# Kernel optimization log

Measured on AMD Instinct MI355X. Metric: run time of the kernel, lower is better.

Reference implementation:

```python
"""One post-norm (DeepNorm) hybrid decoder layer: a macaron pair of half-step SwiGLU FFNs
surrounding a Griffin-style gated merge of three parallel token mixers.

Branches, all reading the same post-normalised residual stream and fed by one combined
input projection:
  A. multi-head latent attention (low-rank compressed q and kv, decoupled shared rotary key)
  B. forgetting attention (FoX): causal softmax with a data-dependent cumulative log-forget bias
  C. cross-attention into BATCH x 256 memory tokens

Inputs:  x (BATCH, SEQ, D_MODEL) f32, mem (BATCH, 256, D_MODEL) f32, positions (BATCH, SEQ) int32,
         per-layer parameters stacked along a leading DEPTH axis.
Output:  (BATCH, SEQ, D_MODEL)
"""
import jax, jax.numpy as jnp
from jax import lax
import numpy as np

D_MODEL = 1024
BATCH = 4
SEQ = 8192
DEPTH = 1

MEM_LEN = 256
MLA_HEADS = 8
MLA_NOPE_DIM = 64
MLA_ROPE_DIM = 32
MLA_V_DIM = 64
MLA_Q_LORA = 384
MLA_KV_LORA = 256
FOX_HEADS = 8
FOX_HEAD_DIM = 64
MEM_HEADS = 4
MEM_HEAD_DIM = 128
N_BRANCHES = 3
D_FF = 2816
BLOCK_Q = 128
ROPE_THETA = 10000.0
LN_EPS = 1e-5
RMS_EPS = 1e-6
DEEPNORM_ALPHA = (2.0 * DEPTH) ** 0.25
DEEPNORM_BETA = (8.0 * DEPTH) ** -0.25
MLA_W = MLA_HEADS * MLA_V_DIM
FOX_W = FOX_HEADS * FOX_HEAD_DIM
MEM_W = MEM_HEADS * MEM_HEAD_DIM
IN_COLS = MLA_Q_LORA + MLA_KV_LORA + MLA_ROPE_DIM + 3 * FOX_W + FOX_HEADS + MEM_W + N_BRANCHES * D_MODEL


def layer_norm(x, g, b):
    xf = x.astype(jnp.float32)
    mu = jnp.mean(xf, axis=-1, keepdims=True)
    var = jnp.mean(jnp.square(xf - mu), axis=-1, keepdims=True)
    y = (xf - mu) * lax.rsqrt(var + LN_EPS)
    return (y * g.astype(jnp.float32) + b.astype(jnp.float32)).astype(x.dtype)


def rms_norm(x, g):
    xf = x.astype(jnp.float32)
    y = xf * lax.rsqrt(jnp.mean(jnp.square(xf), axis=-1, keepdims=True) + RMS_EPS)
    return (y * g.astype(jnp.float32)).astype(x.dtype)


def apply_rope(x, positions):
    half = x.shape[-1] // 2
    inv_freq = ROPE_THETA ** (-jnp.arange(half, dtype=jnp.float32) / half)
    ang = positions.astype(jnp.float32)[..., None] * inv_freq
    cos = jnp.cos(ang)[:, :, None, :].astype(x.dtype)
    sin = jnp.sin(ang)[:, :, None, :].astype(x.dtype)
    x1, x2 = x[..., :half], x[..., half:]
    return jnp.concatenate([x1 * cos - x2 * sin, x2 * cos + x1 * sin], axis=-1)


def swiglu_ffn(x, w_in, w_down):
    a, b = jnp.split(x @ w_in, 2, axis=-1)
    return (jax.nn.silu(a) * b) @ w_down


def causal_block_attention(q, k, v, scale, fcum=None):
    """Causal softmax attention swept over BLOCK_Q-query blocks.
    q, k: (B, H, S, Dk); v: (B, H, S, Dv); fcum: optional (B, H, S) float32 cumulative
    log forget gates F, adding F[t] - F[s] = sum_{s<j<=t} log f_j to logit[t, s]."""
    b, h, s, dk = q.shape
    dv = v.shape[-1]
    nb = s // BLOCK_Q
    q_blocks = q.reshape(b, h, nb, BLOCK_Q, dk).transpose(2, 0, 1, 3, 4)
    key_pos = jnp.arange(s)
    xs = (jnp.arange(nb), q_blocks)
    if fcum is not None:
        xs = xs + (fcum.reshape(b, h, nb, BLOCK_Q).transpose(2, 0, 1, 3),)

    def attend_block(blk):
        i, q_i = blk[0], blk[1]
        logits = jnp.einsum('bhqd,bhkd->bhqk', q_i, k, preferred_element_type=jnp.float32) * scale
        if fcum is not None:
            logits = logits + (blk[2][..., :, None] - fcum[..., None, :])
        q_pos = i * BLOCK_Q + jnp.arange(BLOCK_Q)
        causal = key_pos[None, :] <= q_pos[:, None]
        logits = jnp.where(causal, logits, -jnp.inf)
        p = jax.nn.softmax(logits, axis=-1)
        return jnp.einsum('bhqk,bhkd->bhqd', p.astype(v.dtype), v)

    out = lax.map(attend_block, xs)
    return out.transpose(1, 2, 0, 3, 4).reshape(b, h, s, dv)


def hybrid_mixer(h, mem, positions, w_in, b_gate, mla_q_norm, mla_w_uq, mla_kv_norm, mla_w_ukv,
                 fox_b_f, mem_w_kv, w_br_mla, w_br_fox, w_br_mem, w_out):
    B, S, _ = h.shape
    sizes = (MLA_Q_LORA, MLA_KV_LORA, MLA_ROPE_DIM, FOX_W, FOX_W, FOX_W, FOX_HEADS, MEM_W)
    splits = np.cumsum(sizes).tolist()
    proj = h @ w_in
    c_q, c_kv, k_pe, fq, fk, fv, f_logit, mq, gates = jnp.split(proj, splits, axis=-1)

    q = (rms_norm(c_q, mla_q_norm) @ mla_w_uq).reshape(B, S, MLA_HEADS, MLA_NOPE_DIM + MLA_ROPE_DIM)
    q = jnp.concatenate([q[..., :MLA_NOPE_DIM], apply_rope(q[..., MLA_NOPE_DIM:], positions)], axis=-1)
    kv = (rms_norm(c_kv, mla_kv_norm) @ mla_w_ukv).reshape(B, S, MLA_HEADS, MLA_NOPE_DIM + MLA_V_DIM)
    k_nope, v_mla = kv[..., :MLA_NOPE_DIM], kv[..., MLA_NOPE_DIM:]
    k_rope = apply_rope(k_pe[:, :, None, :], positions)
    k = jnp.concatenate([k_nope, jnp.broadcast_to(k_rope, (B, S, MLA_HEADS, MLA_ROPE_DIM))], axis=-1)
    o_mla = causal_block_attention(q.transpose(0, 2, 1, 3), k.transpose(0, 2, 1, 3),
                                   v_mla.transpose(0, 2, 1, 3),
                                   (MLA_NOPE_DIM + MLA_ROPE_DIM) ** -0.5)
    o_mla = o_mla.transpose(0, 2, 1, 3).reshape(B, S, MLA_W)

    log_f = jax.nn.log_sigmoid((f_logit + fox_b_f).astype(jnp.float32))
    fcum = jnp.cumsum(log_f, axis=1).transpose(0, 2, 1)
    to_heads = lambda t: t.reshape(B, S, FOX_HEADS, FOX_HEAD_DIM).transpose(0, 2, 1, 3)
    o_fox = causal_block_attention(to_heads(fq), to_heads(fk), to_heads(fv),
                                   FOX_HEAD_DIM ** -0.5, fcum)
    o_fox = o_fox.transpose(0, 2, 1, 3).reshape(B, S, FOX_W)

    mk, mv = jnp.split(mem @ mem_w_kv, 2, axis=-1)
    mk = mk.reshape(B, MEM_LEN, MEM_HEADS, MEM_HEAD_DIM)
    mv = mv.reshape(B, MEM_LEN, MEM_HEADS, MEM_HEAD_DIM)
    mqh = mq.reshape(B, S, MEM_HEADS, MEM_HEAD_DIM)
    m_logits = jnp.einsum('bshd,bmhd->bhsm', mqh, mk, preferred_element_type=jnp.float32) * MEM_HEAD_DIM ** -0.5
    m_p = jax.nn.softmax(m_logits, axis=-1).astype(mv.dtype)
    o_mem = jnp.einsum('bhsm,bmhd->bshd', m_p, mv).reshape(B, S, MEM_W)

    g = jax.nn.sigmoid(gates + b_gate).reshape(B, S, N_BRANCHES, D_MODEL)
    merged = (g[:, :, 0] * (o_mla @ w_br_mla)
              + g[:, :, 1] * (o_fox @ w_br_fox)
              + g[:, :, 2] * (o_mem @ w_br_mem))
    return merged @ w_out


def setup_inputs(seed: int = 0) -> dict:
    key = jax.random.key(seed)
    ks = jax.random.split(key, 32)
    L = DEPTH

    def nrm(k, shape, scale):
        return jax.random.normal(k, shape, jnp.float32) * scale

    x = nrm(ks[0], (BATCH, SEQ, D_MODEL), 1.0)
    mem = nrm(ks[1], (BATCH, MEM_LEN, D_MODEL), 1.0)
    start = jax.random.randint(ks[2], (BATCH, 1), 0, 1024, dtype=jnp.int32)
    positions = (start + jnp.arange(SEQ, dtype=jnp.int32)[None, :]).astype(jnp.int32)
    return {
        "x": x,
        "mem": mem,
        "positions": positions,
        "ln1_g": 1.0 + nrm(ks[3], (L, D_MODEL), 0.02),
        "ln1_b": nrm(ks[4], (L, D_MODEL), 0.02),
        "ffn1_w_in": nrm(ks[5], (L, D_MODEL, 2 * D_FF), D_MODEL ** -0.5),
        "ffn1_w_down": nrm(ks[6], (L, D_FF, D_MODEL), D_FF ** -0.5 * DEEPNORM_BETA),
        "w_in": nrm(ks[7], (L, D_MODEL, IN_COLS), D_MODEL ** -0.5),
        "b_gate": nrm(ks[8], (L, N_BRANCHES * D_MODEL), 0.01),
        "mla_q_norm": 1.0 + nrm(ks[9], (L, MLA_Q_LORA), 0.02),
        "mla_w_uq": nrm(ks[10], (L, MLA_Q_LORA, MLA_HEADS * (MLA_NOPE_DIM + MLA_ROPE_DIM)), MLA_Q_LORA ** -0.5),
        "mla_kv_norm": 1.0 + nrm(ks[11], (L, MLA_KV_LORA), 0.02),
        "mla_w_ukv": nrm(ks[12], (L, MLA_KV_LORA, MLA_HEADS * (MLA_NOPE_DIM + MLA_V_DIM)), MLA_KV_LORA ** -0.5),
        "fox_b_f": 2.0 + nrm(ks[13], (L, FOX_HEADS), 0.5),
        "mem_w_kv": nrm(ks[14], (L, D_MODEL, 2 * MEM_W), D_MODEL ** -0.5),
        "w_br_mla": nrm(ks[15], (L, MLA_W, D_MODEL), MLA_W ** -0.5),
        "w_br_fox": nrm(ks[16], (L, FOX_W, D_MODEL), FOX_W ** -0.5),
        "w_br_mem": nrm(ks[17], (L, MEM_W, D_MODEL), MEM_W ** -0.5),
        "w_out": nrm(ks[18], (L, D_MODEL, D_MODEL), D_MODEL ** -0.5 * DEEPNORM_BETA),
        "ln2_g": 1.0 + nrm(ks[19], (L, D_MODEL), 0.02),
        "ln2_b": nrm(ks[20], (L, D_MODEL), 0.02),
        "ffn2_w_in": nrm(ks[21], (L, D_MODEL, 2 * D_FF), D_MODEL ** -0.5),
        "ffn2_w_down": nrm(ks[22], (L, D_FF, D_MODEL), D_FF ** -0.5 * DEEPNORM_BETA),
        "ln3_g": 1.0 + nrm(ks[23], (L, D_MODEL), 0.02),
        "ln3_b": nrm(ks[24], (L, D_MODEL), 0.02),
    }


def reference(x, mem, positions, ln1_g, ln1_b, ffn1_w_in, ffn1_w_down, w_in, b_gate,
              mla_q_norm, mla_w_uq, mla_kv_norm, mla_w_ukv, fox_b_f, mem_w_kv,
              w_br_mla, w_br_fox, w_br_mem, w_out, ln2_g, ln2_b,
              ffn2_w_in, ffn2_w_down, ln3_g, ln3_b):
    for l in range(DEPTH):
        x = layer_norm(DEEPNORM_ALPHA * x + 0.5 * swiglu_ffn(x, ffn1_w_in[l], ffn1_w_down[l]),
                       ln1_g[l], ln1_b[l])
        mix = hybrid_mixer(x, mem, positions, w_in[l], b_gate[l], mla_q_norm[l], mla_w_uq[l],
                           mla_kv_norm[l], mla_w_ukv[l], fox_b_f[l], mem_w_kv[l],
                           w_br_mla[l], w_br_fox[l], w_br_mem[l], w_out[l])
        x = layer_norm(DEEPNORM_ALPHA * x + mix, ln2_g[l], ln2_b[l])
        x = layer_norm(DEEPNORM_ALPHA * x + 0.5 * swiglu_ffn(x, ffn2_w_in[l], ffn2_w_down[l]),
                       ln3_g[l], ln3_b[l])
    return x
```

## Files before the change

kernel.hip:

```cpp
#include <hip/hip_runtime.h>
#include <hip/hip_cooperative_groups.h>
#include <cstdio>
#include <cstdint>
#include <cmath>
namespace cg = cooperative_groups;
namespace pg8 {
#define PG8_LAS __attribute__((address_space(3)))
typedef unsigned short bf16_t;
typedef short bf16x8 __attribute__((ext_vector_type(8)));
typedef float f32x4 __attribute__((ext_vector_type(4)));
typedef unsigned u32x4 __attribute__((ext_vector_type(4)));
constexpr int BM = 256, BK = 64, HALF = 128, HTB = HALF * BK * 2  , STAGE_BYTES = 8 * HTB, NXCD = 8, WGM = 8;

__host__ __device__ __forceinline__ int lds_byte(int r, int c) { const int st = (r >> 4) * 2 + (c >> 5), rr = r & 15, cc = c & 31, ob = rr * 64 + cc * 2; return st * 1024 + (ob ^ (((ob >> 9) & 1) << 5)); }
__host__ __device__ __forceinline__ void stage_rc(int b, int& R, int& C) { const int st = b / 1024, sb = b % 1024, swz = sb ^ (((sb >> 9) & 1) << 5); R = (st >> 1) * 16 + swz / 64; C = (st & 1) * 32 + (swz % 64) / 2; }
__host__ __device__ __forceinline__ int perm32(int rho) { const int n = rho >> 4, i = rho & 15; return 8 * (i >> 2) + 4 * n + (i & 3); }

struct Unit { int pm, pn, am, bn, seg; };
struct Gemm { const bf16_t* A; const bf16_t* Bt; int M, N, K; };

struct StaticOrder {
    int nM, nN, nwg, G, c;
    __host__ __device__ void init(int M, int N, int G_, int c_) { nM = M / BM; nN = N / BM; nwg = nM * nN; G = G_; c = c_; }
    __host__ __device__ bool next(int i, Unit& u) const {
        const long L = (long)i * G + c; if (L >= nwg) return false;
        int wgid = (int)L; { const int q = nwg / NXCD, r = nwg % NXCD, xcd = wgid % NXCD, off = wgid / NXCD; wgid = (xcd < r ? xcd * (q + 1) : r * (q + 1) + (xcd - r) * q) + off; }
        const int nig = WGM * nN, gid = wgid / nig, fm = gid * WGM, gsz = (nM - fm) < WGM ? (nM - fm) : WGM;
        u.pm = fm + ((wgid % nig) % gsz); u.pn = (wgid % nig) / gsz; u.am = u.pm; u.bn = u.pn; u.seg = 0; return true;
    }
};

__device__ __forceinline__ unsigned cvt_pk_bf16(float lo, float hi) { unsigned r; asm volatile("v_cvt_pk_bf16_f32 %0, %1, %2" : "=v"(r) : "v"(lo), "v"(hi)); return r; }
typedef float f32x2 __attribute__((ext_vector_type(2)));
template <class Epi, class Sched, bool ALIGN_EPI = false, bool SP2 = true>
__device__ __forceinline__ void gemm_phase(PG8_LAS unsigned char* lds, const Gemm g, const Sched& S, const Epi& E) {
    int tid_ = threadIdx.x; asm volatile("" : "+v"(tid_));
    const int tid = tid_, wid = __builtin_amdgcn_readfirstlane(tid >> 6), lane = tid & 63, wr = wid >> 2, wc = wid & 3, fr = lane & 15, fq = lane >> 4;
    const int K = g.K, nt = K / BK;
    unsigned voffA[2], voffB[2];
#pragma unroll
    for (int i = 0; i < 2; ++i) { int R, C; stage_rc(tid * 16 + i * 8192, R, C); const int Rb = Epi::PERM ? ((R & ~31) + perm32(R & 31)) : R;
        voffA[i] = (unsigned)(R * K + C) * 2u; voffB[i] = (unsigned)(Rb * K + C) * 2u; }
    const size_t kstep = (size_t)(BK * 2);
    const size_t hstep = (size_t)HALF * K * 2;
    const size_t tstep = 2 * hstep;
    const unsigned ldsw = (unsigned)wid * 1024u;
    const int aoff = lds_byte(wr * 64 + fr, fq * 8), boff = lds_byte(wc * 32 + fr, fq * 8);
#define PG8_SA(b, h) (((b) * 2 + (h)) * HTB)
#define PG8_SB(b, h) ((4 + (b) * 2 + (h)) * HTB)
#define PG8_STAGE(bufoff, gbase, voff) do { _Pragma("unroll") for (int _i = 0; _i < 2; ++_i) \
        __builtin_amdgcn_global_load_lds((const unsigned*)((const char*)(gbase) + (voff)[_i]), (PG8_LAS unsigned*)(lds + (bufoff) + ldsw + _i * 8192), 16, 0, 0); } while (0)
#define PG8_LDA(dst, b, h) do { _Pragma("unroll") for (int m = 0; m < 4; ++m) _Pragma("unroll") for (int k = 0; k < 2; ++k) dst[m][k] = *(const PG8_LAS bf16x8*)(lds + PG8_SA(b, h) + aoff + m * 2048 + k * 1024); } while (0)
#define PG8_LDB(dst, b, h) do { _Pragma("unroll") for (int n = 0; n < 2; ++n) _Pragma("unroll") for (int k = 0; k < 2; ++k) dst[n][k] = *(const PG8_LAS bf16x8*)(lds + PG8_SB(b, h) + boff + n * 2048 + k * 1024); } while (0)
#define PG8_MMA(ai, bj, At, Bt) do { __builtin_amdgcn_s_setprio(1); _Pragma("unroll") for (int m = 0; m < 4; ++m) _Pragma("unroll") for (int n = 0; n < 2; ++n) _Pragma("unroll") for (int k = 0; k < 2; ++k) \
        acc[ai][bj][m][n] = __builtin_amdgcn_mfma_f32_16x16x32_bf16(Bt[n][k], At[m][k], acc[ai][bj][m][n], 0, 0, 0); __builtin_amdgcn_s_setprio(0); } while (0)
#define PG8_WAIT_V(n) asm volatile("s_waitcnt vmcnt(" #n ")" ::: "memory")
#define PG8_WAIT_L(n) asm volatile("s_waitcnt lgkmcnt(" #n ")" ::: "memory")
#define PG8_BAR __builtin_amdgcn_s_barrier()
#define PG8_SCHED __builtin_amdgcn_sched_barrier(0)
    Unit cur, nxt; int ui = 0;
    if (!S.next(0, cur)) return;
    f32x4 acc[2][2][4][2];
#pragma unroll
    for (int a = 0; a < 2; ++a)
#pragma unroll
        for (int b = 0; b < 2; ++b)
#pragma unroll
            for (int m = 0; m < 4; ++m)
#pragma unroll
                for (int n = 0; n < 2; ++n) acc[a][b][m][n] = (f32x4){0.f, 0.f, 0.f, 0.f};
    bf16x8 At[4][2], B0[2][2], B1[2][2];
    const char* cA = (const char*)g.A + (size_t)cur.am * tstep; const char* cB = (const char*)g.Bt + (size_t)cur.bn * tstep;
    if constexpr (SP2) {
        PG8_STAGE(PG8_SB(0, 0), cB, voffB); PG8_STAGE(PG8_SB(0, 1), cB + hstep, voffB); PG8_STAGE(PG8_SA(0, 0), cA, voffA); PG8_STAGE(PG8_SA(0, 1), cA + hstep, voffA);
        if (wr == 1) PG8_BAR;
        PG8_WAIT_V(2); PG8_BAR;
        PG8_STAGE(PG8_SB(1, 0), cB + kstep, voffB); PG8_STAGE(PG8_SA(1, 0), cA + kstep, voffA); PG8_STAGE(PG8_SB(1, 1), cB + hstep + kstep, voffB);
        PG8_WAIT_V(6); PG8_BAR;
    } else {
        PG8_STAGE(PG8_SB(0, 0), cB, voffB); PG8_STAGE(PG8_SA(0, 0), cA, voffA); PG8_STAGE(PG8_SB(0, 1), cB + hstep, voffB); PG8_STAGE(PG8_SA(0, 1), cA + hstep, voffA);
        if (wr == 1) PG8_BAR;
        PG8_WAIT_V(4); PG8_BAR;
        PG8_STAGE(PG8_SB(1, 0), cB + kstep, voffB); PG8_STAGE(PG8_SA(1, 0), cA + kstep, voffA); PG8_STAGE(PG8_SB(1, 1), cB + hstep + kstep, voffB);
        PG8_WAIT_V(6); PG8_BAR;
    }
    for (;;) {
        const bool has_next = S.next(ui + 1, nxt);
        const char* nA = has_next ? (const char*)g.A + (size_t)nxt.am * tstep : cA; const char* nB = has_next ? (const char*)g.Bt + (size_t)nxt.bn * tstep : cB;
#pragma nounroll
        for (int t = 0; t < nt; t += 2) {
            const bool last = (t == nt - 2);
            const char* a1 = cA + (size_t)(t + 1) * kstep;
            const char* a2 = last ? nA : cA + (size_t)(t + 2) * kstep; const char* b2 = last ? nB : cB + (size_t)(t + 2) * kstep;
            const char* a3 = a2 + kstep; const char* b3 = b2 + kstep;
            if constexpr (SP2) {
            PG8_LDB(B0, 0, 0); PG8_LDB(B1, 0, 1); PG8_SCHED; PG8_LDA(At, 0, 0); PG8_STAGE(PG8_SA(1, 1), a1 + hstep, voffA);
            PG8_WAIT_V(8); PG8_WAIT_L(0); PG8_BAR; PG8_MMA(0, 0, At, B0); PG8_MMA(0, 1, At, B1); PG8_BAR; PG8_SCHED;
            PG8_LDA(At, 0, 1); PG8_STAGE(PG8_SB(0, 0), b2, voffB); PG8_STAGE(PG8_SB(0, 1), b2 + hstep, voffB); PG8_STAGE(PG8_SA(0, 0), a2, voffA);
            PG8_WAIT_V(8); PG8_WAIT_L(0); PG8_BAR; PG8_MMA(1, 0, At, B0); PG8_MMA(1, 1, At, B1); PG8_BAR; PG8_SCHED;
            PG8_LDB(B0, 1, 0); PG8_LDB(B1, 1, 1); PG8_SCHED; PG8_LDA(At, 1, 0); PG8_STAGE(PG8_SA(0, 1), a2 + hstep, voffA);
            PG8_WAIT_V(8); PG8_WAIT_L(0); PG8_BAR; PG8_MMA(0, 0, At, B0); PG8_MMA(0, 1, At, B1); PG8_BAR; PG8_SCHED;
            PG8_LDA(At, 1, 1); PG8_STAGE(PG8_SB(1, 0), b3, voffB); PG8_STAGE(PG8_SB(1, 1), b3 + hstep, voffB); PG8_STAGE(PG8_SA(1, 0), a3, voffA);
            PG8_WAIT_V(8); PG8_WAIT_L(0); PG8_BAR; PG8_MMA(1, 0, At, B0); PG8_MMA(1, 1, At, B1); PG8_BAR; PG8_SCHED;
            } else {
            PG8_LDB(B0, 0, 0); PG8_SCHED; PG8_LDA(At, 0, 0); PG8_STAGE(PG8_SA(1, 1), a1 + hstep, voffA);
            PG8_WAIT_L(8); PG8_BAR; PG8_WAIT_L(0); PG8_MMA(0, 0, At, B0); PG8_BAR; PG8_SCHED;
            PG8_LDB(B1, 0, 1); PG8_STAGE(PG8_SB(0, 0), b2, voffB);
            PG8_BAR; PG8_WAIT_L(0); PG8_MMA(0, 1, At, B1); PG8_BAR;
            PG8_LDA(At, 0, 1); PG8_STAGE(PG8_SA(0, 0), a2, voffA);
            PG8_BAR; PG8_WAIT_L(0); PG8_MMA(1, 0, At, B0); PG8_BAR; PG8_SCHED;
            PG8_STAGE(PG8_SB(0, 1), b2 + hstep, voffB);
            PG8_WAIT_V(6); PG8_BAR; PG8_MMA(1, 1, At, B1); PG8_BAR;
            PG8_LDB(B0, 1, 0); PG8_SCHED; PG8_LDA(At, 1, 0); PG8_STAGE(PG8_SA(0, 1), a2 + hstep, voffA);
            PG8_WAIT_L(8); PG8_BAR; PG8_WAIT_L(0); PG8_MMA(0, 0, At, B0); PG8_BAR; PG8_SCHED;
            PG8_LDB(B1, 1, 1); PG8_STAGE(PG8_SB(1, 0), b3, voffB);
            PG8_BAR; PG8_WAIT_L(0); PG8_MMA(0, 1, At, B1); PG8_BAR;
            PG8_LDA(At, 1, 1); PG8_STAGE(PG8_SA(1, 0), a3, voffA);
            PG8_BAR; PG8_WAIT_L(0); PG8_MMA(1, 0, At, B0); PG8_BAR; PG8_SCHED;
            PG8_STAGE(PG8_SB(1, 1), b3 + hstep, voffB);
            PG8_WAIT_V(6); PG8_BAR; PG8_MMA(1, 1, At, B1); PG8_BAR;
            }
        }
        if constexpr (ALIGN_EPI) { if (wr == 0) PG8_BAR; }
        E(acc, cur, wr, wc, fr, fq);
        if (!has_next) break;
        if (!Epi::keep(cur)) {
#pragma unroll
        for (int a = 0; a < 2; ++a)
#pragma unroll
            for (int b = 0; b < 2; ++b)
#pragma unroll
                for (int m = 0; m < 4; ++m)
#pragma unroll
                    for (int n = 0; n < 2; ++n) acc[a][b][m][n] = (f32x4){0.f, 0.f, 0.f, 0.f};
        }
        cur = nxt; cA = nA; cB = nB; ++ui;
        if constexpr (ALIGN_EPI) { if (wr == 1) PG8_BAR; }
    }
    PG8_WAIT_V(0);
    if constexpr (!ALIGN_EPI) { if (wr == 0) PG8_BAR; }
    PG8_BAR;
#undef PG8_SA
#undef PG8_SB
#undef PG8_STAGE
#undef PG8_LDA
#undef PG8_LDB
#undef PG8_MMA
#undef PG8_WAIT_V
#undef PG8_WAIT_L
#undef PG8_BAR
#undef PG8_SCHED
}

struct SegOrder {
    StaticOrder b; int nseg, aM, bN;
    __device__ void init(int M, int N, int G_, int c_, int nseg_) { b.init(M, N, G_, c_); nseg = nseg_; aM = M / BM; bN = N / BM; }
    __device__ bool next(int i, Unit& u) const { if (!b.next(i / nseg, u)) return false; const int s = i % nseg; u.seg = s; u.am = u.pm + s * aM; u.bn = u.pn + s * bN; return true; }
};

constexpr float LOG2E = 1.4426950408889634f;
__device__ __forceinline__ float sigm(float x) { return __builtin_amdgcn_rcpf(1.f + __expf(-x)); }
__device__ __forceinline__ u32x4 pack8(const f32x4 v0, const f32x4 v1) { u32x4 w; w.x = cvt_pk_bf16(v0[0], v0[1]); w.y = cvt_pk_bf16(v0[2], v0[3]); w.z = cvt_pk_bf16(v1[0], v1[1]); w.w = cvt_pk_bf16(v1[2], v1[3]); return w; }
__device__ __forceinline__ void unpack8(const u32x4 w, f32x4& v0, f32x4& v1) {
    v0[0] = __uint_as_float(w.x << 16); v0[1] = __uint_as_float(w.x & 0xffff0000u); v0[2] = __uint_as_float(w.y << 16); v0[3] = __uint_as_float(w.y & 0xffff0000u);
    v1[0] = __uint_as_float(w.z << 16); v1[1] = __uint_as_float(w.z & 0xffff0000u); v1[2] = __uint_as_float(w.w << 16); v1[3] = __uint_as_float(w.w & 0xffff0000u); }

struct EpiPlain {
    static constexpr bool PERM = true; static __device__ __forceinline__ bool keep(const Unit&) { return false; }
    bf16_t* O; int ldc; float sc;
    __device__ __forceinline__ void operator()(f32x4 (&acc)[2][2][4][2], const Unit& u, int wr, int wc, int fr, int fq) const {
        const int row0 = u.pm * BM + wr * 64 + fr, col0 = u.pn * BM + wc * 32 + 8 * fq;
#pragma unroll
        for (int ai = 0; ai < 2; ++ai)
#pragma unroll
            for (int m = 0; m < 4; ++m) { bf16_t* rowp = O + (size_t)(row0 + ai * HALF + m * 16) * ldc + col0;
#pragma unroll
                for (int bj = 0; bj < 2; ++bj) *(u32x4*)(rowp + bj * HALF) = pack8(acc[ai][bj][m][0] * sc, acc[ai][bj][m][1] * sc); }
    }
};
struct EpiSwiglu {
    static constexpr bool PERM = true; static __device__ __forceinline__ bool keep(const Unit&) { return false; }
    bf16_t* H; int ldh;
    __device__ __forceinline__ void operator()(f32x4 (&acc)[2][2][4][2], const Unit& u, int wr, int wc, int fr, int fq) const {
        const int row0 = u.pm * BM + wr * 64 + fr, col0 = u.pn * HALF + wc * 32 + 8 * fq;
#pragma unroll
        for (int ai = 0; ai < 2; ++ai)
#pragma unroll
            for (int m = 0; m < 4; ++m) {
                f32x4 v0, v1;
#pragma unroll
                for (int i = 0; i < 4; ++i) { const float a0 = acc[ai][0][m][0][i], a1 = acc[ai][0][m][1][i];
                    v0[i] = a0 * sigm(a0) * acc[ai][1][m][0][i]; v1[i] = a1 * sigm(a1) * acc[ai][1][m][1][i]; }
                *(u32x4*)(H + (size_t)(row0 + ai * HALF + m * 16) * ldh + col0) = pack8(v0, v1); }
    }
};
struct EpiRes {
    static constexpr bool PERM = false; static __device__ __forceinline__ bool keep(const Unit&) { return false; }
    const float* res; float* out; float alpha, beta;
    __device__ __forceinline__ void operator()(f32x4 (&acc)[2][2][4][2], const Unit& u, int wr, int wc, int fr, int fq) const {
        const int row0 = u.pm * BM + wr * 64 + fr, col0 = u.pn * BM + wc * 32 + 4 * fq;
#pragma unroll
        for (int ai = 0; ai < 2; ++ai)
#pragma unroll
            for (int m = 0; m < 4; ++m) { const size_t off = (size_t)(row0 + ai * HALF + m * 16) * 1024 + col0;
#pragma unroll
                for (int bj = 0; bj < 2; ++bj)
#pragma unroll
                    for (int n = 0; n < 2; ++n) { const f32x4 r = *(const f32x4*)(res + off + bj * HALF + n * 16); *(f32x4*)(out + off + bj * HALF + n * 16) = r * alpha + acc[ai][bj][m][n] * beta; } }
    }
};
struct EpiProj {
    static constexpr bool PERM = true; static __device__ __forceinline__ bool keep(const Unit&) { return false; }
    bf16_t *G, *FQ, *FK, *FV, *MQ, *CQ, *CKV; float* SIDE; const float* bgate;
    __device__ __forceinline__ void operator()(f32x4 (&acc)[2][2][4][2], const Unit& u, int wr, int wc, int fr, int fq) const {
        const int row0 = u.pm * BM + wr * 64 + fr, pn = u.pn;
#pragma unroll
        for (int bj = 0; bj < 2; ++bj) {
            const int col = pn * BM + bj * HALF + wc * 32 + 8 * fq;
            bf16_t* base; int ld, dcol; float sc = 1.f; bool gate = false;
            if (pn < 12) { base = G; ld = 3072; dcol = col; gate = true; }
            else if (pn < 14) { const int c = col - 3072; base = FQ; ld = 768; dcol = (c >> 6) * 96 + (c & 63); sc = 0.125f * LOG2E; }
            else if (pn < 16) { const int c = col - 3584; base = FK; ld = 640; dcol = (c >> 6) * 80 + (c & 63); }
            else if (pn < 18) { base = FV; ld = 512; dcol = col - 4096; }
            else if (pn < 20) { base = MQ; ld = 768; dcol = col - 4608; sc = 0.08838834764831845f * LOG2E; }
            else { const int bc = col - 5120;
                if (bc < 384) { base = CQ; ld = 384; dcol = bc; } else if (bc < 640) { base = CKV; ld = 256; dcol = bc - 384; } else { base = nullptr; ld = 0; dcol = bc; } }
            f32x4 b0 = (f32x4){0.f, 0.f, 0.f, 0.f}, b1 = b0;
            if (gate) { b0 = *(const f32x4*)(bgate + col); b1 = *(const f32x4*)(bgate + col + 4); }
            const bool side = (pn == 22) && (bj == 1) && (wc == 0 || (wc == 1 && fq == 0));
#pragma unroll
            for (int ai = 0; ai < 2; ++ai)
#pragma unroll
                for (int m = 0; m < 4; ++m) { const size_t row = (size_t)(row0 + ai * HALF + m * 16);
                    f32x4 v0 = acc[ai][bj][m][0], v1 = acc[ai][bj][m][1];
                    if (gate) {
#pragma unroll
                        for (int i = 0; i < 4; ++i) { v0[i] = sigm(v0[i] + b0[i]); v1[i] = sigm(v1[i] + b1[i]); } }
                    else { v0 = v0 * sc; v1 = v1 * sc; }
                    if (base) *(u32x4*)(base + row * ld + dcol) = pack8(v0, v1);
                    if (side) { float* sp = SIDE + row * 40 + (dcol - 640); *(f32x4*)sp = v0; *(f32x4*)(sp + 4) = v1; } }
        }
    }
};
struct EpiKvup {
    static constexpr bool PERM = true; static __device__ __forceinline__ bool keep(const Unit&) { return false; }
    bf16_t* KN; bf16_t* VM;
    __device__ __forceinline__ void operator()(f32x4 (&acc)[2][2][4][2], const Unit& u, int wr, int wc, int fr, int fq) const {
        const int row0 = u.pm * BM + wr * 64 + fr; bf16_t* base = ((wc < 2) ? KN : VM) + (2 * u.pn) * 64 + (wc & 1) * 32 + 8 * fq;
#pragma unroll
        for (int ai = 0; ai < 2; ++ai)
#pragma unroll
            for (int m = 0; m < 4; ++m) { bf16_t* rowp = base + (size_t)(row0 + ai * HALF + m * 16) * 512;
#pragma unroll
                for (int bj = 0; bj < 2; ++bj) *(u32x4*)(rowp + bj * 64) = pack8(acc[ai][bj][m][0], acc[ai][bj][m][1]); }
    }
};
struct EpiBranch {
    static constexpr bool PERM = true; static __device__ __forceinline__ bool keep(const Unit& u) { return u.seg < 2; }
    const bf16_t* G; bf16_t* MG;
    __device__ __forceinline__ void operator()(f32x4 (&acc)[2][2][4][2], const Unit& u, int wr, int wc, int fr, int fq) const {
        const int row0 = u.pm * BM + wr * 64 + fr, col0 = u.pn * BM + wc * 32 + 8 * fq, seg = u.seg;
#pragma unroll
        for (int ai = 0; ai < 2; ++ai)
#pragma unroll
            for (int m = 0; m < 4; ++m) { const size_t row = (size_t)(row0 + ai * HALF + m * 16);
#pragma unroll
                for (int bj = 0; bj < 2; ++bj) { const int col = col0 + bj * HALF;
                    f32x4 ga0, ga1; unpack8(*(const u32x4*)(G + row * 3072 + seg * 1024 + col), ga0, ga1);
                    if (seg < 2) { f32x4 gb0, gb1; unpack8(*(const u32x4*)(G + row * 3072 + (seg + 1) * 1024 + col), gb0, gb1);
#pragma unroll
                        for (int i = 0; i < 4; ++i) { acc[ai][bj][m][0][i] *= fmaxf(ga0[i], 1e-30f) / fmaxf(gb0[i], 1e-30f); acc[ai][bj][m][1][i] *= fmaxf(ga1[i], 1e-30f) / fmaxf(gb1[i], 1e-30f); } }
                    else { f32x4 v0, v1;
#pragma unroll
                        for (int i = 0; i < 4; ++i) { v0[i] = acc[ai][bj][m][0][i] * fmaxf(ga0[i], 1e-30f); v1[i] = acc[ai][bj][m][1][i] * fmaxf(ga1[i], 1e-30f); }
                        *(u32x4*)(MG + row * 1024 + col) = pack8(v0, v1); } } }
    }
};
}

namespace att {
using pg8::bf16_t;
typedef short bf16x8 __attribute__((ext_vector_type(8)));
typedef short s16x4 __attribute__((ext_vector_type(4)));
typedef float f32x16 __attribute__((ext_vector_type(16)));
typedef unsigned u32x4 __attribute__((ext_vector_type(4)));
typedef unsigned u32x2 __attribute__((ext_vector_type(2)));
typedef float f32x4 __attribute__((ext_vector_type(4)));
#define ATT_LAS __attribute__((address_space(3)))
struct Args {
    const bf16_t* Q; int qp;
    const bf16_t* KA; int kap;
    const bf16_t* KB; int kbp;
    const bf16_t* V; int vp;
    bf16_t* O; int op;
    const float* RC; const float* RSN;
    const float* F2; float kmax;
};
__device__ __forceinline__ unsigned cvtpk(float lo, float hi) { unsigned r; asm volatile("v_cvt_pk_bf16_f32 %0, %1, %2" : "=v"(r) : "v"(lo), "v"(hi)); return r; }
__device__ __forceinline__ s16x4 vtr(const ATT_LAS unsigned char* p) { return __builtin_bit_cast(s16x4, __builtin_amdgcn_ds_read_tr16_b64_v4i16((ATT_LAS s16x4*)p)); }

template <int DKC, int DVB, bool CAUSAL, bool ROPE, int RG, bool PRUNE>
__device__ __forceinline__ void attn_unit(const Args a, long qrow0, long krow0, int q0, int NT, ATT_LAS unsigned char* lds) {
    int tid_ = threadIdx.x; asm volatile("" : "+v"(tid_));
    const int tid = tid_, lane = tid & 63, r32 = lane & 31, hi = lane >> 5;
    const int wid = __builtin_amdgcn_readfirstlane(tid >> 6);
    constexpr int KSLOT = DKC * 2048, VSLOT = DVB * 4096, NKC = 2 * DKC, KL = (NKC + 7) / 8, VL = (DVB * 4 + 7) / 8;
    ATT_LAS unsigned char* Kb = lds; ATT_LAS unsigned char* Vb = lds + 2 * KSLOT;
    const int wrow = wid * 32 * RG;
    bf16x8 qr[RG][DKC];
#pragma unroll
    for (int g = 0; g < RG; ++g) {
        const bf16_t* qrow = a.Q + (size_t)(qrow0 + wrow + g * 32 + r32) * a.qp + hi * 8;
#pragma unroll
        for (int c = 0; c < DKC; ++c) qr[g][c] = *(const bf16x8*)(qrow + c * 16);
        if constexpr (ROPE) {
            const size_t trow = (size_t)(qrow0 + wrow + g * 32 + r32) * 16 + 8 * hi;
            const f32x4 c0 = *(const f32x4*)(a.RC + trow), c1 = *(const f32x4*)(a.RC + trow + 4), s0 = *(const f32x4*)(a.RSN + trow), s1 = *(const f32x4*)(a.RSN + trow + 4);
            bf16x8 x1 = qr[g][4], x2 = qr[g][5];
#pragma unroll
            for (int j = 0; j < 8; ++j) { const float cc = j < 4 ? c0[j & 3] : c1[j & 3], ss = j < 4 ? s0[j & 3] : s1[j & 3];
                const float a1 = __uint_as_float((unsigned)(unsigned short)x1[j] << 16), a2 = __uint_as_float((unsigned)(unsigned short)x2[j] << 16);
                const float r1 = a1 * cc - a2 * ss, r2 = a2 * cc + a1 * ss;
                x1[j] = (short)(cvtpk(r1, 0.f) & 0xffffu); x2[j] = (short)(cvtpk(r2, 0.f) & 0xffffu); }
            qr[g][4] = x1; qr[g][5] = x2;
        }
    }
#define ATT_DMA(t, buf) do { const size_t kr_ = (size_t)(krow0 + 64 * (t)); \
    _Pragma("unroll") for (int j = 0; j < KL; ++j) { const int c8 = wid + 8 * j; if (c8 < NKC) { \
        const bf16_t* src = (c8 < 8) ? (a.KA + (kr_ + lane) * a.kap + c8 * 8) : (a.KB + (kr_ + lane) * a.kbp + (c8 - 8) * 8); \
        __builtin_amdgcn_global_load_lds((const unsigned*)src, (ATT_LAS unsigned*)(Kb + (buf) * KSLOT + c8 * 1024), 16, 0, 0); } } \
    _Pragma("unroll") for (int j = 0; j < VL; ++j) { const int pc = wid + 8 * j; if (pc < DVB * 4) { \
        __builtin_amdgcn_global_load_lds((const unsigned*)(a.V + (kr_ + 16 * (pc & 3) + (lane >> 2)) * a.vp + 32 * (pc >> 2) + (lane & 3) * 8), (ATT_LAS unsigned*)(Vb + (buf) * VSLOT + pc * 1024), 16, 0, 0); } } } while (0)
    float ub[RG]; bool gdone[RG]; bool wdone = false;
    ATT_LAS unsigned* cnt = (ATT_LAS unsigned*)(lds + 2 * KSLOT + 2 * VSLOT);
    if constexpr (PRUNE) {
#pragma unroll
        for (int g = 0; g < RG; ++g) { float nq = 0.f;
#pragma unroll
            for (int c = 0; c < 4; ++c)
#pragma unroll
                for (int j = 0; j < 8; ++j) { const float v = __uint_as_float((unsigned)(unsigned short)qr[g][c][j] << 16); nq += v * v; }
            nq += __shfl_xor(nq, 32);
            ub[g] = sqrtf(nq) * a.kmax + 2.f + a.F2[q0 + wrow + g * 32 + r32]; gdone[g] = false; }
        if (tid == 0) cnt[0] = 0u;
    }
    ATT_DMA(PRUNE ? NT - 1 : 0, 0);
    asm volatile("s_waitcnt vmcnt(0)" ::: "memory");
    __syncthreads();
    f32x16 o[RG][DVB];
    float mrun[RG], lrun[RG];
#pragma unroll
    for (int g = 0; g < RG; ++g) { mrun[g] = -1e30f; lrun[g] = 0.f;
#pragma unroll
        for (int d = 0; d < DVB; ++d)
#pragma unroll
            for (int r = 0; r < 16; ++r) o[g][d][r] = 0.f; }
    const int koff = hi * 1024 + r32 * 16;
    const int voff = ((lane >> 4) & 1) * 32 + (lane & 3) * 8 + (4 * hi + ((lane & 15) >> 2)) * 64;
    const int qw0 = q0 + wrow;
    for (int it = 0; it < NT; ++it) {
        const int t = PRUNE ? NT - 1 - it : it, buf = it & 1;
        if constexpr (PRUNE) { if (tid == 0) cnt[(it + 1) % 3] = 0u; }
        if (it + 1 < NT) ATT_DMA(PRUNE ? t - 1 : t + 1, buf ^ 1);
        const bool active = (!CAUSAL || (64 * t <= qw0 + 32 * RG - 1)) && !(PRUNE && wdone);
        if (active) {
            f32x16 s0[RG], s1[RG];
#pragma unroll
            for (int g = 0; g < RG; ++g)
#pragma unroll
                for (int r = 0; r < 16; ++r) { s0[g][r] = 0.f; s1[g][r] = 0.f; }
            const ATT_LAS unsigned char* kp = Kb + buf * KSLOT + koff;
#pragma unroll
            for (int c = 0; c < DKC; ++c) {
                const bf16x8 k0 = *(const ATT_LAS bf16x8*)(kp + c * 2048), k1 = *(const ATT_LAS bf16x8*)(kp + c * 2048 + 512);
#pragma unroll
                for (int g = 0; g < RG; ++g) {
                    s0[g] = __builtin_amdgcn_mfma_f32_32x32x16_bf16(k0, qr[g][c], s0[g], 0, 0, 0);
                    s1[g] = __builtin_amdgcn_mfma_f32_32x32x16_bf16(k1, qr[g][c], s1[g], 0, 0, 0);
                }
            }
            u32x4 pw[RG][4];
#pragma unroll
            for (int g = 0; g < RG; ++g) {
                if (CAUSAL && (64 * t + 63 > qw0 + 32 * g)) {
                    const int kb = 64 * t + 4 * hi, qpos = qw0 + 32 * g + r32;
#pragma unroll
                    for (int r = 0; r < 16; ++r) { const int kv = kb + (r & 3) + 8 * (r >> 2); if (kv > qpos) s0[g][r] = -INFINITY; if (kv + 32 > qpos) s1[g][r] = -INFINITY; }
                }
                float rm = __builtin_fmaxf(s0[g][0], s1[g][0]);
#pragma unroll
                for (int r = 1; r < 16; ++r) rm = __builtin_fmaxf(__builtin_fmaxf(rm, s0[g][r]), s1[g][r]);
                rm = __builtin_fmaxf(rm, __shfl_xor(rm, 32));
                const float mn = __builtin_fmaxf(mrun[g], rm);
                if (__builtin_amdgcn_ballot_w64(mn > mrun[g]) != 0ull) {
                    const float alpha = __builtin_amdgcn_exp2f(mrun[g] - mn);
                    lrun[g] *= alpha;
#pragma unroll
                    for (int d = 0; d < DVB; ++d)
#pragma unroll
                        for (int r = 0; r < 16; ++r) o[g][d][r] *= alpha;
                    mrun[g] = mn;
                }
                float sum = 0.f;
#pragma unroll
                for (int r = 0; r < 16; ++r) { s0[g][r] = __builtin_amdgcn_exp2f(s0[g][r] - mn); s1[g][r] = __builtin_amdgcn_exp2f(s1[g][r] - mn); sum += s0[g][r] + s1[g][r]; }
                lrun[g] += sum;
                if constexpr (PRUNE) { if (t > 0) { const float f2e = a.F2[64 * t - 1];
                    if (__builtin_amdgcn_ballot_w64((ub[g] - f2e - mrun[g]) < -40.f) == ~0ull) gdone[g] = true; } }
#pragma unroll
                for (int i = 0; i < 4; ++i) { pw[g][0][i] = cvtpk(s0[g][2 * i], s0[g][2 * i + 1]); pw[g][1][i] = cvtpk(s0[g][8 + 2 * i], s0[g][9 + 2 * i]);
                    pw[g][2][i] = cvtpk(s1[g][2 * i], s1[g][2 * i + 1]); pw[g][3][i] = cvtpk(s1[g][8 + 2 * i], s1[g][9 + 2 * i]); }
            }
            const ATT_LAS unsigned char* vpp = Vb + buf * VSLOT + voff;
#pragma unroll
            for (int d = 0; d < DVB; ++d)
#pragma unroll
                for (int ks = 0; ks < 4; ++ks) {
                    const s16x4 lo = vtr(vpp + d * 4096 + ks * 1024), hh = vtr(vpp + d * 4096 + ks * 1024 + 512);
                    const bf16x8 vf = (bf16x8){lo[0], lo[1], lo[2], lo[3], hh[0], hh[1], hh[2], hh[3]};
#pragma unroll
                    for (int g = 0; g < RG; ++g) o[g][d] = __builtin_amdgcn_mfma_f32_32x32x16_bf16(vf, __builtin_bit_cast(bf16x8, pw[g][ks]), o[g][d], 0, 0, 0);
                }
        }
        if constexpr (PRUNE) { bool all = true;
#pragma unroll
            for (int g = 0; g < RG; ++g) all = all && gdone[g];
            wdone = wdone || all;
            if (wdone && lane == 0) __hip_atomic_fetch_add(cnt + (it % 3), 1u, __ATOMIC_RELAXED, __HIP_MEMORY_SCOPE_WORKGROUP); }
        asm volatile("s_waitcnt vmcnt(0) lgkmcnt(0)" ::: "memory");
        __syncthreads();
        if constexpr (PRUNE) { if (((volatile ATT_LAS unsigned*)cnt)[it % 3] == 8u) break; }
    }
    if constexpr (PRUNE) __syncthreads();
#pragma unroll
    for (int g = 0; g < RG; ++g) {
        const float lt = lrun[g] + __shfl_xor(lrun[g], 32);
        const float inv = 1.f / lt;
        bf16_t* orow = a.O + (size_t)(qrow0 + wrow + g * 32 + r32) * a.op + 4 * hi;
#pragma unroll
        for (int d = 0; d < DVB; ++d)
#pragma unroll
            for (int gg = 0; gg < 4; ++gg) { u32x2 w; w.x = cvtpk(o[g][d][4 * gg] * inv, o[g][d][4 * gg + 1] * inv); w.y = cvtpk(o[g][d][4 * gg + 2] * inv, o[g][d][4 * gg + 3] * inv);
                *(u32x2*)(orow + 32 * d + 8 * gg) = w; }
    }
#undef ATT_DMA
}
}

using pg8::bf16_t; using pg8::f32x4; using pg8::u32x4;
#define LAS __attribute__((address_space(3)))
constexpr int NB = 4, S = 8192, T = NB * S, D = 1024, FF = 2816, NPROJ = 5888, NWAVES = 8;
constexpr float ALPHA = 1.189207115002721f;
constexpr size_t MiB = 1u << 20;
constexpr size_t WS_RS = 2 * MiB;
constexpr size_t WS_RC = 3 * MiB;
constexpr size_t WS_RSN = 5 * MiB;
constexpr size_t WS_SIDE = 7 * MiB;
constexpr size_t WS_MEMB = 12 * MiB;
constexpr size_t WS_MEMKV = 14 * MiB;
constexpr size_t WS_WIN = 16 * MiB;
constexpr size_t WS_WUQ = 28 * MiB;
constexpr size_t WS_WUKV = 29 * MiB;
constexpr size_t WS_WMKV = 30 * MiB;
constexpr size_t WS_KR = 32 * MiB;
constexpr size_t WS_XB = 34 * MiB;
constexpr size_t WS_QM = 34 * MiB;
constexpr size_t WS_WBR = 82 * MiB;
constexpr size_t WS_WOUT = 87 * MiB;
constexpr size_t WS_H = 98 * MiB;
constexpr size_t WS_G = 98 * MiB;
constexpr size_t WS_SLOT0 = 290 * MiB;
constexpr size_t WS_FQ = 338 * MiB;
constexpr size_t WS_MQ = 386 * MiB;
constexpr size_t WS_FK = 434 * MiB;
constexpr size_t WS_FV = 474 * MiB;
constexpr size_t WS_KN = 434 * MiB;
constexpr size_t WS_VM = 466 * MiB;
constexpr size_t WS_MG = 434 * MiB;
constexpr size_t WS_WA = 480 * MiB;
constexpr size_t WS_WD = 491 * MiB;
constexpr size_t WS_END = 512 * MiB;
static_assert(WS_FV + (size_t)T * 512 * 2 <= WS_END && WS_WD + (size_t)1024 * 2816 * 2 <= WS_END && WS_FQ - WS_SLOT0 == (size_t)T * 768 * 2 && WS_MQ - WS_FQ == (size_t)T * 768 * 2, "ws map");
constexpr int LDS_BYTES = 147456;

__device__ __forceinline__ unsigned f2bf(float f) { unsigned u = __builtin_bit_cast(unsigned, f); return (u + 0x7fffu + ((u >> 16) & 1u)) >> 16; }
__device__ __forceinline__ unsigned pk2(float lo, float hi) { return f2bf(lo) | (f2bf(hi) << 16); }
__device__ __forceinline__ float bf2f(unsigned b) { return __uint_as_float(b << 16); }
__device__ __forceinline__ float wave_sum(float v) {
#pragma unroll
    for (int o = 1; o < 64; o <<= 1) v += __shfl_xor(v, o);
    return v;
}
#define LDS_WAIT() asm volatile("s_waitcnt lgkmcnt(0)" ::: "memory")

__device__ __forceinline__ int map_ffn(int c) { return c < FF ? ((c >> 7) << 8) + (c & 127) : (((c - FF) >> 7) << 8) + 128 + ((c - FF) & 127); }
__device__ __forceinline__ int map_win(int c) {
    if (c < 384) return 5120 + c;
    if (c < 640) return 5504 + (c - 384);
    if (c < 672) return 5760 + (c - 640);
    if (c < 1184) return 3072 + (c - 672);
    if (c < 1696) return 3584 + (c - 1184);
    if (c < 2208) return 4096 + (c - 1696);
    if (c < 2216) return 5792 + (c - 2208);
    if (c < 2728) return 4608 + (c - 2216);
    return c - 2728;
}
template <int MODE>
__device__ __forceinline__ void tr_mat(const float* __restrict__ W, int K, int N, const float* __restrict__ ks, bf16_t* WT, int ldt, int kmul, LAS float* scr, int gw, int NGW, int lane) {
    const int nblk = (N + 31) / 32, items = (K / 64) * nblk;
    for (int it = gw; it < items; it += NGW) {
        const int kb = it / nblk, nb = it % nblk, k0 = 64 * kb, n0 = 32 * nb;
        const int nn = n0 + (lane & 31); const bool ok = nn < N;
#pragma unroll 8
        for (int i = 0; i < 32; ++i) { const int kk = 2 * i + (lane >> 5); float v = ok ? W[(size_t)(k0 + kk) * N + nn] : 0.f; if (ks) v *= ks[k0 + kk]; scr[kk * 33 + (lane & 31)] = v; }
        LDS_WAIT(); asm volatile("" ::: "memory");
        const int c = lane & 7, dc = kb * kmul + 8 * c;
#pragma unroll
        for (int j = 0; j < 4; ++j) { const int n = (lane >> 3) + 8 * j, sc = n0 + n;
            if (sc < N) { const LAS float* s = scr + (8 * c) * 33 + n;
                u32x4 o; o.x = pk2(s[0 * 33], s[1 * 33]); o.y = pk2(s[2 * 33], s[3 * 33]); o.z = pk2(s[4 * 33], s[5 * 33]); o.w = pk2(s[6 * 33], s[7 * 33]);
                const int dr = MODE == 1 ? map_ffn(sc) : (MODE == 2 ? map_win(sc) : sc);
                *(u32x4*)(WT + (size_t)dr * ldt + dc) = o; } }
        LDS_WAIT(); asm volatile("" ::: "memory");
    }
}
__device__ __forceinline__ void cvt_copy(const float* __restrict__ src, bf16_t* dst, size_t n, size_t gt, size_t NTH) {
    for (size_t i = gt * 8; i < n; i += NTH * 8) { const f32x4 a = *(const f32x4*)(src + i), b = *(const f32x4*)(src + i + 4);
        u32x4 o; o.x = pk2(a[0], a[1]); o.y = pk2(a[2], a[3]); o.z = pk2(b[0], b[1]); o.w = pk2(b[2], b[3]); *(u32x4*)(dst + i) = o; }
}
__device__ __forceinline__ void ln_row(const float* xrow, const float* __restrict__ g, const float* __restrict__ b, float* outf, bf16_t* outb, int lane) {
    f32x4 v[4]; float s = 0.f;
#pragma unroll
    for (int j = 0; j < 4; ++j) { v[j] = *(const f32x4*)(xrow + 4 * lane + 256 * j); s += (v[j][0] + v[j][1]) + (v[j][2] + v[j][3]); }
    const float mean = wave_sum(s) * (1.f / D); float s2 = 0.f;
#pragma unroll
    for (int j = 0; j < 4; ++j) { v[j] = v[j] - mean; s2 += (v[j][0] * v[j][0] + v[j][1] * v[j][1]) + (v[j][2] * v[j][2] + v[j][3] * v[j][3]); }
    const float rstd = 1.f / sqrtf(wave_sum(s2) * (1.f / D) + 1e-5f);
#pragma unroll
    for (int j = 0; j < 4; ++j) { const f32x4 gg = *(const f32x4*)(g + 4 * lane + 256 * j), bb = *(const f32x4*)(b + 4 * lane + 256 * j);
        const f32x4 y = v[j] * rstd * gg + bb;
        if (outf) *(f32x4*)(outf + 4 * lane + 256 * j) = y;
        if (outb) { unsigned long long w = (unsigned long long)pk2(y[0], y[1]) | ((unsigned long long)pk2(y[2], y[3]) << 32); *(unsigned long long*)(outb + 4 * lane + 256 * j) = w; } }
}

#define XB_TMO      128
#define XB_XCNT(j)  (256  + 64 * (j))
#define XB_XSUB(j)  (1280 + 64 * (j))
#define XB_XGEN(j)  (2304 + 64 * (j))
#define XB_TOP      3328
#define XB_TOPGEN   3392
#define XCD_BAR_WORDS 3456
#define XB_SPIN_CAP (1u << 18)

__device__ __forceinline__ unsigned xb_ld(unsigned* p)              { return __hip_atomic_load(p, __ATOMIC_RELAXED, __HIP_MEMORY_SCOPE_AGENT); }
__device__ __forceinline__ unsigned xb_add(unsigned* p, unsigned v) { return __hip_atomic_fetch_add(p, v, __ATOMIC_RELAXED, __HIP_MEMORY_SCOPE_AGENT); }
__device__ __forceinline__ unsigned xb_xcc_id() { return (unsigned)__builtin_amdgcn_s_getreg((3 << 11) | 20) & 0xFu; }
#define XB_SPIN(cond, bar) do { unsigned _sp = 0; while (cond) { __builtin_amdgcn_s_sleep(1); \
    if ((++_sp & 255u) == 0u) { if (xb_ld(&(bar)[XB_TMO])) break; if (_sp > XB_SPIN_CAP) { atomicAdd(&(bar)[XB_TMO], 1u); break; } } } } while (0)

struct XcdBarrier {
    unsigned* bar; unsigned x;
    volatile LAS unsigned* st;
};

__device__ __forceinline__ XcdBarrier xcd_barrier_post(unsigned* bar, volatile LAS unsigned* st) {
    XcdBarrier b; b.bar = bar; b.x = xb_xcc_id(); b.st = st;
    if (threadIdx.x == 0) (void)xb_add(&bar[XB_XCNT(b.x)], 1u);
    return b;
}
__device__ __forceinline__ void xcd_barrier_complete(unsigned* bar, unsigned x, unsigned& nloc, unsigned& nx) {
    const unsigned G = gridDim.x * gridDim.y * gridDim.z;
    unsigned sum, cnt, mine, sp = 0u;
    for (;;) {
        sum = 0u; cnt = 0u; mine = 0u;
#pragma unroll
        for (unsigned j = 0; j < 16; ++j) { const unsigned c = xb_ld(&bar[XB_XCNT(j)]); sum += c; cnt += (c > 0u) ? 1u : 0u; mine = (j == x) ? c : mine; }
        if (sum == G) break;
        __builtin_amdgcn_s_sleep(1);
        if ((++sp & 255u) == 0u) { if (xb_ld(&bar[XB_TMO])) break; if (sp > XB_SPIN_CAP) { atomicAdd(&bar[XB_TMO], 1u); break; } }
    }
    nloc = mine > 0u ? mine : 1u; nx = cnt > 0u ? cnt : 1u;
}

__device__ __forceinline__ void xcd_barrier(const XcdBarrier& b) {
    asm volatile("s_waitcnt vmcnt(0)" ::: "memory");
    __syncthreads();
    if (threadIdx.x == 0) {
        unsigned* bar = b.bar;
        __builtin_amdgcn_s_waitcnt(0);
        unsigned nloc = b.st[0], nx = b.st[1];
        if (nloc == 0u) { xcd_barrier_complete(bar, b.x, nloc, nx); b.st[0] = nloc; b.st[1] = nx; }
        const unsigned old = xb_add(&bar[XB_XSUB(b.x)], 1u);
        const unsigned gen = old / nloc;
        if (old + 1u == (gen + 1u) * nloc) {
            __builtin_amdgcn_fence(__ATOMIC_RELEASE, "agent");
            asm volatile("s_waitcnt vmcnt(0)" ::: "memory");
            const unsigned og = xb_add(&bar[XB_TOP], 1u);
            const unsigned tg = og / nx;
            if (og + 1u == (tg + 1u) * nx) xb_add(&bar[XB_TOPGEN], 1u);
            else XB_SPIN(xb_ld(&bar[XB_TOPGEN]) == tg, bar);
            __builtin_amdgcn_fence(__ATOMIC_ACQUIRE, "agent");
            xb_add(&bar[XB_XGEN(b.x)], 1u);
            asm volatile("s_waitcnt vmcnt(0)" ::: "memory");
        } else {
            XB_SPIN(xb_ld(&bar[XB_XGEN(b.x)]) == gen, bar);
            __builtin_amdgcn_fence(__ATOMIC_ACQUIRE, "agent");
            asm volatile("s_waitcnt vmcnt(0)" ::: "memory");
        }
    }
    __syncthreads();
}

#ifndef PH_MASK
#define PH_MASK 0xFFFF
#endif
struct Params { const float* in[25]; float* out; unsigned char* ws; };

__global__ void __launch_bounds__(NWAVES * 64) mega_fwd(Params p) {
    extern __shared__ __attribute__((aligned(16))) unsigned char lds_raw[];
    cg::grid_group grid = cg::this_grid();
    LAS unsigned char* lds = (LAS unsigned char*)lds_raw;
    const int tid = threadIdx.x, lane = tid & 63, wave = __builtin_amdgcn_readfirstlane(tid >> 6);
    const int G = gridDim.x, bx = blockIdx.x;
    const int gw = bx * NWAVES + wave, NGW = G * NWAVES;
    const size_t gt = (size_t)bx * (NWAVES * 64) + tid, NTH = (size_t)G * (NWAVES * 64);
    unsigned char* ws = p.ws;
    const float* x = p.in[0]; const float* mem = p.in[1]; const int* positions = (const int*)p.in[2];
    float* R = p.out;
    float* KMAX = (float*)(ws + WS_RS); float* F2T = (float*)(ws + 1 * MiB); float* RC = (float*)(ws + WS_RC); float* RSN = (float*)(ws + WS_RSN); float* SIDE = (float*)(ws + WS_SIDE);
    bf16_t* MEMB = (bf16_t*)(ws + WS_MEMB); bf16_t* MEMKV = (bf16_t*)(ws + WS_MEMKV);
    bf16_t* WIN = (bf16_t*)(ws + WS_WIN); bf16_t* WUQ = (bf16_t*)(ws + WS_WUQ); bf16_t* WUKV = (bf16_t*)(ws + WS_WUKV); bf16_t* WMKV = (bf16_t*)(ws + WS_WMKV);
    bf16_t* KR = (bf16_t*)(ws + WS_KR); bf16_t* XB = (bf16_t*)(ws + WS_XB); bf16_t* QM = (bf16_t*)(ws + WS_QM); bf16_t* WBR = (bf16_t*)(ws + WS_WBR); bf16_t* WOUT = (bf16_t*)(ws + WS_WOUT);
    bf16_t* HB = (bf16_t*)(ws + WS_H); bf16_t* GB = (bf16_t*)(ws + WS_G); bf16_t* SLOT0 = (bf16_t*)(ws + WS_SLOT0); bf16_t* CQ = SLOT0; bf16_t* CKV = SLOT0 + (size_t)T * 384; bf16_t* FQ = (bf16_t*)(ws + WS_FQ); bf16_t* MQ = (bf16_t*)(ws + WS_MQ);
    bf16_t* FK = (bf16_t*)(ws + WS_FK); bf16_t* FV = (bf16_t*)(ws + WS_FV); bf16_t* KN = (bf16_t*)(ws + WS_KN); bf16_t* VM = (bf16_t*)(ws + WS_VM); bf16_t* MG = (bf16_t*)(ws + WS_MG);
    bf16_t* WA = (bf16_t*)(ws + WS_WA); bf16_t* WD = (bf16_t*)(ws + WS_WD);
    LAS float* scr = (LAS float*)(lds + wave * 16384);
    volatile LAS unsigned* MISC = (volatile LAS unsigned*)(lds + 131072 + 256);
    if (tid < 2) MISC[tid] = 0u;
    unsigned* barw = (unsigned*)ws;
    if (bx == 0) for (int i = tid; i < XCD_BAR_WORDS; i += NWAVES * 64) barw[i] = 0u;

#if (PH_MASK >> 0) & 1
    tr_mat<1>(p.in[5], D, 2 * FF, nullptr, WA, D, 64, scr, gw, NGW, lane);
    tr_mat<0>(p.in[6], FF, D, nullptr, WD, FF, 64, scr, gw, NGW, lane);
    tr_mat<2>(p.in[7], D, 5800, nullptr, WIN, D, 64, scr, gw, NGW, lane);
    tr_mat<0>(p.in[10], 384, 768, p.in[9], WUQ, 384, 64, scr, gw, NGW, lane);
    tr_mat<0>(p.in[12], 256, 1024, p.in[11], WUKV, 256, 64, scr, gw, NGW, lane);
    tr_mat<0>(p.in[14], D, 1024, nullptr, WMKV, D, 64, scr, gw, NGW, lane);
    for (size_t i = gt * 8; i < (size_t)88 * D; i += NTH * 8) *(u32x4*)(WIN + (size_t)5800 * D + i) = (u32x4){0u, 0u, 0u, 0u};
    cvt_copy(x, XB, (size_t)T * D, gt, NTH);
    cvt_copy(mem, MEMB, (size_t)NB * 256 * D, gt, NTH);
    for (size_t i = gt; i < (size_t)T * 16; i += NTH) {
        const int row = (int)(i >> 4), f = (int)(i & 15);
        const float invf = (float)exp2(-(double)f * (13.287712379549449 / 16.0));
        const float ang = (float)positions[row] * invf;
        const double rev = (double)ang * 0.15915494309189535; const float fr = (float)(rev - __builtin_rint(rev));
        RC[i] = __builtin_amdgcn_cosf(fr); RSN[i] = __builtin_amdgcn_sinf(fr);
    }
#endif
    grid.sync();
    const XcdBarrier xb = xcd_barrier_post(barw, MISC);

#if (PH_MASK >> 1) & 1
    { pg8::Gemm g{XB, WA, T, 2 * FF, D}; pg8::StaticOrder so; so.init(T, 2 * FF, G, bx);
      pg8::EpiSwiglu E{HB, FF}; pg8::gemm_phase<pg8::EpiSwiglu, pg8::StaticOrder, true>(lds, g, so, E); }
#endif
    xcd_barrier(xb);
#if (PH_MASK >> 2) & 1
    { pg8::Gemm g{HB, WD, T, D, FF}; pg8::StaticOrder so; so.init(T, D, G, bx);
      pg8::EpiRes E{x, R, ALPHA, 0.5f}; pg8::gemm_phase<pg8::EpiRes, pg8::StaticOrder, true>(lds, g, so, E); }
#endif
    xcd_barrier(xb);
#if (PH_MASK >> 3) & 1
    for (int m = gw; m < T; m += NGW) ln_row(R + (size_t)m * D, p.in[3], p.in[4], R + (size_t)m * D, XB + (size_t)m * D, lane);
    { pg8::Gemm g{MEMB, WMKV, NB * 256, 1024, D}; pg8::StaticOrder so; so.init(NB * 256, 1024, G, (bx + 128) % G);
      pg8::EpiPlain E{MEMKV, 1024, 1.f}; pg8::gemm_phase<pg8::EpiPlain, pg8::StaticOrder, true>(lds, g, so, E); }
#endif
    xcd_barrier(xb);
#if (PH_MASK >> 4) & 1
    { pg8::Gemm g{XB, WIN, T, NPROJ, D}; pg8::StaticOrder so; so.init(T, NPROJ, G, bx);
      pg8::EpiProj E{GB, FQ, FK, FV, MQ, CQ, CKV, SIDE, p.in[8]}; pg8::gemm_phase<pg8::EpiProj, pg8::StaticOrder, true>(lds, g, so, E); }
#endif
    xcd_barrier(xb);
#if (PH_MASK >> 5) & 1
    if (bx < 32) {
        const int b = bx >> 3, h = bx & 7; LAS double* sh = (LAS double*)lds;
        const float bfh = p.in[13][h]; float lf[16]; double loc = 0.0;
#pragma unroll
        for (int j = 0; j < 16; ++j) { const float xx = SIDE[((size_t)b * S + 16 * tid + j) * 40 + 32 + h] + bfh; lf[j] = fminf(xx, 0.f) - log1pf(__expf(-fabsf(xx))); loc += (double)lf[j]; }
        float kmx = 0.f;
        for (int j = 0; j < 16; ++j) { const bf16_t* kr = FK + ((size_t)b * S + 16 * tid + j) * 640 + h * 80; float sq = 0.f;
#pragma unroll
            for (int c = 0; c < 8; ++c) { f32x4 k0, k1; pg8::unpack8(*(const u32x4*)(kr + 8 * c), k0, k1);
#pragma unroll
                for (int i = 0; i < 4; ++i) sq += k0[i] * k0[i] + k1[i] * k1[i]; }
            kmx = fmaxf(kmx, sq); }
#pragma unroll
        for (int o = 1; o < 64; o <<= 1) kmx = fmaxf(kmx, __shfl_xor(kmx, o));
        LAS float* shk = (LAS float*)(lds + 8192);
        if (lane == 0) shk[wave] = kmx;
        sh[tid] = loc; __syncthreads();
        if (tid == 0) { float mk = shk[0];
#pragma unroll
            for (int w = 1; w < 8; ++w) mk = fmaxf(mk, shk[w]);
            KMAX[bx] = sqrtf(mk) * 1.001f; }
        double run = 0.0; for (int j = 0; j < tid; ++j) run += sh[j];
#pragma unroll
        for (int j = 0; j < 16; ++j) { run += (double)lf[j];
            const float f2 = (float)(run * 1.4426950408889634);
            const unsigned h1 = f2bf(f2); const float r1 = f2 - bf2f(h1); const unsigned h2 = f2bf(r1); const float r2 = r1 - bf2f(h2); const unsigned h3 = f2bf(r2);
            const size_t row = (size_t)b * S + 16 * tid + j; const unsigned one = 0x3f80u, z = 0u;
            F2T[(size_t)bx * S + 16 * tid + j] = f2;
            u32x4* qd = (u32x4*)(FQ + row * 768 + h * 96 + 64);
            qd[0] = (u32x4){one | (one << 16), one | (h1 << 16), h2 | (h3 << 16), z}; qd[1] = (u32x4){z, z, z, z}; qd[2] = (u32x4){z, z, z, z}; qd[3] = (u32x4){z, z, z, z};
            u32x4* kd = (u32x4*)(FK + row * 640 + h * 80 + 64);
            const unsigned n1 = h1 ^ 0x8000u, n2 = h2 ^ 0x8000u, n3 = h3 ^ 0x8000u;
            kd[0] = (u32x4){n1 | (n2 << 16), n3 | (one << 16), one | (one << 16), z}; kd[1] = (u32x4){z, z, z, z}; }
        __syncthreads();
    }
    for (int m = gw; m < T; m += NGW) {
        f32x4 a0, a1, c0, c1; float sq = 0.f, sq2 = 0.f;
        if (lane < 48) { pg8::unpack8(*(const u32x4*)(CQ + (size_t)m * 384 + lane * 8), a0, a1);
#pragma unroll
            for (int i = 0; i < 4; ++i) sq += a0[i] * a0[i] + a1[i] * a1[i]; }
        if (lane < 32) { pg8::unpack8(*(const u32x4*)(CKV + (size_t)m * 256 + lane * 8), c0, c1);
#pragma unroll
            for (int i = 0; i < 4; ++i) sq2 += c0[i] * c0[i] + c1[i] * c1[i]; }
        const float rq = 1.f / sqrtf(wave_sum(sq) * (1.f / 384.f) + 1e-6f), rkv = 1.f / sqrtf(wave_sum(sq2) * (1.f / 256.f) + 1e-6f);
        if (lane < 48) *(u32x4*)(CQ + (size_t)m * 384 + lane * 8) = pg8::pack8(a0 * rq, a1 * rq);
        if (lane < 32) *(u32x4*)(CKV + (size_t)m * 256 + lane * 8) = pg8::pack8(c0 * rkv, c1 * rkv);
        if (lane < 16) { const float x1 = SIDE[(size_t)m * 40 + lane], x2 = SIDE[(size_t)m * 40 + 16 + lane], c = RC[(size_t)m * 16 + lane], s = RSN[(size_t)m * 16 + lane];
            KR[(size_t)m * 32 + lane] = (bf16_t)f2bf(x1 * c - x2 * s); KR[(size_t)m * 32 + 16 + lane] = (bf16_t)f2bf(x2 * c + x1 * s); }
        if (lane < 32) *(u32x4*)(MQ + (size_t)m * 768 + 512 + lane * 8) = (u32x4){0u, 0u, 0u, 0u};
    }
    tr_mat<0>(p.in[15], 512, D, nullptr, WBR, 768, 96, scr, gw, NGW, lane);
    tr_mat<0>(p.in[16], 512, D, nullptr, WBR + (size_t)1024 * 768, 768, 96, scr, gw, NGW, lane);
    tr_mat<0>(p.in[17], 512, D, nullptr, WBR + (size_t)2048 * 768, 768, 64, scr, gw, NGW, lane);
    tr_mat<0>(p.in[18], D, D, nullptr, WOUT, D, 64, scr, gw, NGW, lane);
    for (size_t i = gt; i < (size_t)3 * 1024 * 32; i += NTH) {
        const int r = (int)(i >> 5), c = (int)(i & 31); bf16_t* rowp = WBR + (size_t)r * 768;
        const int col = (r < 2048) ? ((c >> 2) * 96 + 64 + (c & 3) * 8) : (512 + c * 8);
        *(u32x4*)(rowp + col) = (u32x4){0u, 0u, 0u, 0u};
    }
    __syncthreads();
    for (int u = bx; u < NB * 4 * 32; u += G) {
        const int b = u >> 7, hm = (u >> 5) & 3, qb = u & 31;
        att::Args a{MQ + hm * 128, 768, MEMKV + hm * 128, 1024, MEMKV + hm * 128 + 64, 1024, MEMKV + 512 + hm * 128, 1024, MQ + hm * 128, 768, nullptr, nullptr, nullptr, 0.f};
        att::attn_unit<8, 4, false, false, 1, false>(a, (long)b * S + qb * 256, (long)b * 256, 0, 4, lds);
    }
#endif
    xcd_barrier(xb);
#if (PH_MASK >> 6) & 1
    for (int u = bx; u < 512; u += G) {
        const int v = u & 255, i = u >> 8, vcu = (v & 7) * 32 + (v >> 3), bh = vcu >> 3, s = vcu & 7;
        const int qb = (i == 0) ? s : 15 - s; const int b = bh >> 3, h = bh & 7;
        att::Args a{FQ + h * 96, 768, FK + h * 80, 640, FK + h * 80 + 64, 640, FV + h * 64, 512, FQ + h * 96, 768, nullptr, nullptr, F2T + (size_t)bh * S, KMAX[bh]};
        att::attn_unit<5, 2, true, false, 2, true>(a, (long)b * S + qb * 512, (long)b * S, qb * 512, 8 * (qb + 1), lds);
    }
#endif
    xcd_barrier(xb);
#if (PH_MASK >> 7) & 1
    { pg8::Gemm g{CQ, WUQ, T, 768, 384}; pg8::StaticOrder so; so.init(T, 768, G, bx);
      pg8::EpiPlain E{QM, 768, 0.10206207261596577f * pg8::LOG2E}; pg8::gemm_phase<pg8::EpiPlain, pg8::StaticOrder, true>(lds, g, so, E); }
    { pg8::Gemm g{CKV, WUKV, T, 1024, 256}; pg8::StaticOrder so; so.init(T, 1024, G, bx);
      pg8::EpiKvup E{KN, VM}; pg8::gemm_phase<pg8::EpiKvup, pg8::StaticOrder, true>(lds, g, so, E); }
#endif
    xcd_barrier(xb);
#if (PH_MASK >> 8) & 1
    for (int u = bx; u < 512; u += G) {
        const int v = u & 255, i = u >> 8, vcu = (v & 7) * 32 + (v >> 3), bh = vcu >> 3, s = vcu & 7;
        const int qb = (i == 0) ? s : 15 - s; const int b = bh >> 3, h = bh & 7;
        att::Args a{QM + h * 96, 768, KN + h * 64, 512, KR, 32, VM + h * 64, 512, SLOT0 + h * 96, 768, RC, RSN, nullptr, 0.f};
        att::attn_unit<6, 2, true, true, 2, false>(a, (long)b * S + qb * 512, (long)b * S, qb * 512, 8 * (qb + 1), lds);
    }
#endif
    xcd_barrier(xb);
#if (PH_MASK >> 9) & 1
    { pg8::Gemm g{SLOT0, WBR, T, D, 768}; pg8::SegOrder so; so.init(T, D, G, bx, 3);
      pg8::EpiBranch E{GB, MG}; pg8::gemm_phase<pg8::EpiBranch, pg8::SegOrder, true>(lds, g, so, E); }
#endif
    xcd_barrier(xb);
#if (PH_MASK >> 10) & 1
    { pg8::Gemm g{MG, WOUT, T, D, D}; pg8::StaticOrder so; so.init(T, D, G, bx);
      pg8::EpiRes E{R, R, ALPHA, 1.f}; pg8::gemm_phase<pg8::EpiRes, pg8::StaticOrder, true>(lds, g, so, E); }
#endif
    xcd_barrier(xb);
#if (PH_MASK >> 11) & 1
    for (int m = gw; m < T; m += NGW) ln_row(R + (size_t)m * D, p.in[19], p.in[20], R + (size_t)m * D, XB + (size_t)m * D, lane);
    tr_mat<1>(p.in[21], D, 2 * FF, nullptr, WA, D, 64, scr, gw, NGW, lane);
    tr_mat<0>(p.in[22], FF, D, nullptr, WD, FF, 64, scr, gw, NGW, lane);
#endif
    xcd_barrier(xb);
#if (PH_MASK >> 12) & 1
    { pg8::Gemm g{XB, WA, T, 2 * FF, D}; pg8::StaticOrder so; so.init(T, 2 * FF, G, bx);
      pg8::EpiSwiglu E{HB, FF}; pg8::gemm_phase<pg8::EpiSwiglu, pg8::StaticOrder, true>(lds, g, so, E); }
#endif
    xcd_barrier(xb);
#if (PH_MASK >> 13) & 1
    { pg8::Gemm g{HB, WD, T, D, FF}; pg8::StaticOrder so; so.init(T, D, G, bx);
      pg8::EpiRes E{R, R, ALPHA, 0.5f}; pg8::gemm_phase<pg8::EpiRes, pg8::StaticOrder, true>(lds, g, so, E); }
#endif
    xcd_barrier(xb);
#if (PH_MASK >> 14) & 1
    for (int m = gw; m < T; m += NGW) ln_row(R + (size_t)m * D, p.in[23], p.in[24], R + (size_t)m * D, nullptr, lane);
#endif
}

extern "C" void kernel_launch(void* const* d_in, const int* in_sizes, int n_in, void* d_out, int out_size, void* d_ws, size_t ws_size, hipStream_t stream) {
    static int grid = 0;
    if (grid == 0) {
        if (n_in != 25 || out_size != T * D || ws_size < WS_END) { fprintf(stderr, "kernel_launch: unexpected shapes (n_in %d out %d ws %zu)\n", n_in, out_size, ws_size); grid = -1; return; }
        int dev = 0, cus = 0, per = 0;
        (void)hipGetDevice(&dev); (void)hipDeviceGetAttribute(&cus, hipDeviceAttributeMultiprocessorCount, dev);
        (void)hipFuncSetAttribute((const void*)mega_fwd, hipFuncAttributeMaxDynamicSharedMemorySize, LDS_BYTES);
        (void)hipOccupancyMaxActiveBlocksPerMultiprocessor(&per, (const void*)mega_fwd, NWAVES * 64, LDS_BYTES);
        if (per < 1) per = 1;
        grid = cus * per;
        fprintf(stderr, "kernel_launch: grid %d (cus %d x %d), ws %zu\n", grid, cus, per, ws_size);
    }
    if (grid < 0) return;
    Params p{};
    for (int i = 0; i < 25; ++i) p.in[i] = (const float*)d_in[i];
    p.out = (float*)d_out; p.ws = (unsigned char*)d_ws;
    void* args[] = {&p};
    const hipError_t e = hipLaunchCooperativeKernel((const void*)mega_fwd, dim3(grid), dim3(NWAVES * 64), args, LDS_BYTES, stream);
    if (e != hipSuccess) fprintf(stderr, "kernel_launch: cooperative launch failed: %s (grid %d)\n", hipGetErrorString(e), grid);
}
```

Baseline: 3.015 ms.

## Compact FoX/mem head layouts and build forget-bias columns on the fly

Result: faster. 2.889 ms (-4.2%).

```diff
diff --git a/kernel.hip b/kernel.hip
--- a/kernel.hip
+++ b/kernel.hip
@@ -153,9 +153,9 @@
 }
 
 struct SegOrder {
-    StaticOrder b; int nseg, aM, bN;
-    __device__ void init(int M, int N, int G_, int c_, int nseg_) { b.init(M, N, G_, c_); nseg = nseg_; aM = M / BM; bN = N / BM; }
-    __device__ bool next(int i, Unit& u) const { if (!b.next(i / nseg, u)) return false; const int s = i % nseg; u.seg = s; u.am = u.pm + s * aM; u.bn = u.pn + s * bN; return true; }
+    StaticOrder b; int a1, a2, bN;
+    __device__ void init(int M, int N, int G_, int c_, int a1_, int a2_) { b.init(M, N, G_, c_); a1 = a1_; a2 = a2_; bN = N / BM; }
+    __device__ bool next(int i, Unit& u) const { if (!b.next(i / 3, u)) return false; const int s = i % 3; u.seg = s; u.am = u.pm + (s == 0 ? 0 : (s == 1 ? a1 : a2)); u.bn = u.pn + s * bN; return true; }
 };
 
 constexpr float LOG2E = 1.4426950408889634f;
@@ -219,10 +219,10 @@
             const int col = pn * BM + bj * HALF + wc * 32 + 8 * fq;
             bf16_t* base; int ld, dcol; float sc = 1.f; bool gate = false;
             if (pn < 12) { base = G; ld = 3072; dcol = col; gate = true; }
-            else if (pn < 14) { const int c = col - 3072; base = FQ; ld = 768; dcol = (c >> 6) * 96 + (c & 63); sc = 0.125f * LOG2E; }
-            else if (pn < 16) { const int c = col - 3584; base = FK; ld = 640; dcol = (c >> 6) * 80 + (c & 63); }
+            else if (pn < 14) { base = FQ; ld = 512; dcol = col - 3072; sc = 0.125f * LOG2E; }
+            else if (pn < 16) { base = FK; ld = 512; dcol = col - 3584; }
             else if (pn < 18) { base = FV; ld = 512; dcol = col - 4096; }
-            else if (pn < 20) { base = MQ; ld = 768; dcol = col - 4608; sc = 0.08838834764831845f * LOG2E; }
+            else if (pn < 20) { base = MQ; ld = 512; dcol = col - 4608; sc = 0.08838834764831845f * LOG2E; }
             else { const int bc = col - 5120;
                 if (bc < 384) { base = CQ; ld = 384; dcol = bc; } else if (bc < 640) { base = CKV; ld = 256; dcol = bc - 384; } else { base = nullptr; ld = 0; dcol = bc; } }
             f32x4 b0 = (f32x4){0.f, 0.f, 0.f, 0.f}, b1 = b0;
@@ -269,7 +269,7 @@
                     f32x4 ga0, ga1; unpack8(*(const u32x4*)(G + row * 3072 + seg * 1024 + col), ga0, ga1);
                     if (seg < 2) { f32x4 gb0, gb1; unpack8(*(const u32x4*)(G + row * 3072 + (seg + 1) * 1024 + col), gb0, gb1);
 #pragma unroll
-                        for (int i = 0; i < 4; ++i) { acc[ai][bj][m][0][i] *= fmaxf(ga0[i], 1e-30f) / fmaxf(gb0[i], 1e-30f); acc[ai][bj][m][1][i] *= fmaxf(ga1[i], 1e-30f) / fmaxf(gb1[i], 1e-30f); } }
+                        for (int i = 0; i < 4; ++i) { acc[ai][bj][m][0][i] *= fmaxf(ga0[i], 1e-30f) * __builtin_amdgcn_rcpf(fmaxf(gb0[i], 1e-30f)); acc[ai][bj][m][1][i] *= fmaxf(ga1[i], 1e-30f) * __builtin_amdgcn_rcpf(fmaxf(gb1[i], 1e-30f)); } }
                     else { f32x4 v0, v1;
 #pragma unroll
                         for (int i = 0; i < 4; ++i) { v0[i] = acc[ai][bj][m][0][i] * fmaxf(ga0[i], 1e-30f); v1[i] = acc[ai][bj][m][1][i] * fmaxf(ga1[i], 1e-30f); }
@@ -304,7 +304,7 @@
     int tid_ = threadIdx.x; asm volatile("" : "+v"(tid_));
     const int tid = tid_, lane = tid & 63, r32 = lane & 31, hi = lane >> 5;
     const int wid = __builtin_amdgcn_readfirstlane(tid >> 6);
-    constexpr int KSLOT = DKC * 2048, VSLOT = DVB * 4096, NKC = 2 * DKC, KL = (NKC + 7) / 8, VL = (DVB * 4 + 7) / 8;
+    constexpr int KSLOT = DKC * 2048, VSLOT = DVB * 4096, NKC = PRUNE ? 8 : 2 * DKC, KL = (NKC + 7) / 8, VL = (DVB * 4 + 7) / 8;
     ATT_LAS unsigned char* Kb = lds; ATT_LAS unsigned char* Vb = lds + 2 * KSLOT;
     const int wrow = wid * 32 * RG;
     bf16x8 qr[RG][DKC];
@@ -312,7 +312,15 @@
     for (int g = 0; g < RG; ++g) {
         const bf16_t* qrow = a.Q + (size_t)(qrow0 + wrow + g * 32 + r32) * a.qp + hi * 8;
 #pragma unroll
-        for (int c = 0; c < DKC; ++c) qr[g][c] = *(const bf16x8*)(qrow + c * 16);
+        for (int c = 0; c < (PRUNE ? 4 : DKC); ++c) qr[g][c] = *(const bf16x8*)(qrow + c * 16);
+        if constexpr (PRUNE) {
+            const float f2 = a.F2[q0 + wrow + g * 32 + r32];
+            const unsigned h1 = cvtpk(f2, 0.f) & 0xffffu; const float r1 = f2 - __uint_as_float(h1 << 16);
+            const unsigned h2 = cvtpk(r1, 0.f) & 0xffffu; const float r2 = r1 - __uint_as_float(h2 << 16); const unsigned h3 = cvtpk(r2, 0.f) & 0xffffu;
+            u32x4 w = (u32x4){0x3f803f80u, 0x3f80u | (h1 << 16), h2 | (h3 << 16), 0u};
+            if (hi) w = (u32x4){0u, 0u, 0u, 0u};
+            qr[g][4] = __builtin_bit_cast(bf16x8, w);
+        }
         if constexpr (ROPE) {
             const size_t trow = (size_t)(qrow0 + wrow + g * 32 + r32) * 16 + 8 * hi;
             const f32x4 c0 = *(const f32x4*)(a.RC + trow), c1 = *(const f32x4*)(a.RC + trow + 4), s0 = *(const f32x4*)(a.RSN + trow), s1 = *(const f32x4*)(a.RSN + trow + 4);
@@ -344,6 +352,14 @@
             ub[g] = sqrtf(nq) * a.kmax + 2.f + a.F2[q0 + wrow + g * 32 + r32]; gdone[g] = false; }
         if (tid == 0) cnt[0] = 0u;
     }
+    float fst = 0.f;
+#define ATT_KBIAS(buf) do { const unsigned h1 = cvtpk(fst, 0.f) & 0xffffu; const float r1 = fst - __uint_as_float(h1 << 16); \
+        const unsigned h2 = cvtpk(r1, 0.f) & 0xffffu; const float r2 = r1 - __uint_as_float(h2 << 16); const unsigned h3 = cvtpk(r2, 0.f) & 0xffffu; \
+        *(ATT_LAS u32x4*)(Kb + (buf) * KSLOT + 8 * 1024 + lane * 16) = (u32x4){(h1 ^ 0x8000u) | ((h2 ^ 0x8000u) << 16), (h3 ^ 0x8000u) | 0x3f800000u, 0x3f803f80u, 0u}; } while (0)
+    if constexpr (PRUNE) {
+        if (wid == 0) { fst = a.F2[64 * (NT - 1) + lane]; ATT_KBIAS(0); }
+        if (wid == 1) { *(ATT_LAS u32x4*)(Kb + 9 * 1024 + lane * 16) = (u32x4){0u, 0u, 0u, 0u}; *(ATT_LAS u32x4*)(Kb + KSLOT + 9 * 1024 + lane * 16) = (u32x4){0u, 0u, 0u, 0u}; }
+    }
     ATT_DMA(PRUNE ? NT - 1 : 0, 0);
     asm volatile("s_waitcnt vmcnt(0)" ::: "memory");
     __syncthreads();
@@ -361,7 +377,7 @@
     for (int it = 0; it < NT; ++it) {
         const int t = PRUNE ? NT - 1 - it : it, buf = it & 1;
         if constexpr (PRUNE) { if (tid == 0) cnt[(it + 1) % 3] = 0u; }
-        if (it + 1 < NT) ATT_DMA(PRUNE ? t - 1 : t + 1, buf ^ 1);
+        if (it + 1 < NT) { ATT_DMA(PRUNE ? t - 1 : t + 1, buf ^ 1); if constexpr (PRUNE) { if (wid == 0) fst = a.F2[64 * (t - 1) + lane]; } }
         const bool active = (!CAUSAL || (64 * t <= qw0 + 32 * RG - 1)) && !(PRUNE && wdone);
         if (active) {
             f32x16 s0[RG], s1[RG];
@@ -422,7 +438,8 @@
                     for (int g = 0; g < RG; ++g) o[g][d] = __builtin_amdgcn_mfma_f32_32x32x16_bf16(vf, __builtin_bit_cast(bf16x8, pw[g][ks]), o[g][d], 0, 0, 0);
                 }
         }
-        if constexpr (PRUNE) { bool all = true;
+        if constexpr (PRUNE) { if (wid == 0 && it + 1 < NT) ATT_KBIAS(buf ^ 1);
+            bool all = true;
 #pragma unroll
             for (int g = 0; g < RG; ++g) all = all && gdone[g];
             wdone = wdone || all;
@@ -444,6 +461,7 @@
                 *(u32x2*)(orow + 32 * d + 8 * gg) = w; }
     }
 #undef ATT_DMA
+#undef ATT_KBIAS
 }
 }
 
@@ -471,16 +489,17 @@
 constexpr size_t WS_G = 98 * MiB;
 constexpr size_t WS_SLOT0 = 290 * MiB;
 constexpr size_t WS_FQ = 338 * MiB;
-constexpr size_t WS_MQ = 386 * MiB;
-constexpr size_t WS_FK = 434 * MiB;
-constexpr size_t WS_FV = 474 * MiB;
-constexpr size_t WS_KN = 434 * MiB;
-constexpr size_t WS_VM = 466 * MiB;
-constexpr size_t WS_MG = 434 * MiB;
+constexpr size_t WS_MQ = 434 * MiB;
+constexpr size_t WS_FK = 370 * MiB;
+constexpr size_t WS_FV = 402 * MiB;
+constexpr size_t WS_KN = 370 * MiB;
+constexpr size_t WS_VM = 402 * MiB;
+constexpr size_t WS_MG = 370 * MiB;
 constexpr size_t WS_WA = 480 * MiB;
 constexpr size_t WS_WD = 491 * MiB;
 constexpr size_t WS_END = 512 * MiB;
-static_assert(WS_FV + (size_t)T * 512 * 2 <= WS_END && WS_WD + (size_t)1024 * 2816 * 2 <= WS_END && WS_FQ - WS_SLOT0 == (size_t)T * 768 * 2 && WS_MQ - WS_FQ == (size_t)T * 768 * 2, "ws map");
+constexpr size_t ATILE = (size_t)256 * 512 * 2;
+static_assert(WS_MQ + (size_t)T * 512 * 2 <= WS_WA && WS_WD + (size_t)1024 * 2816 * 2 <= WS_END && (WS_FQ - WS_SLOT0) % ATILE == 0 && (WS_MQ - WS_SLOT0) % ATILE == 0 && WS_MG + (size_t)T * 1024 * 2 <= WS_MQ, "ws map");
 constexpr int LDS_BYTES = 147456;
 
 __device__ __forceinline__ unsigned f2bf(float f) { unsigned u = __builtin_bit_cast(unsigned, f); return (u + 0x7fffu + ((u >> 16) & 1u)) >> 16; }
@@ -525,7 +544,15 @@
     }
 }
 __device__ __forceinline__ void cvt_copy(const float* __restrict__ src, bf16_t* dst, size_t n, size_t gt, size_t NTH) {
-    for (size_t i = gt * 8; i < n; i += NTH * 8) { const f32x4 a = *(const f32x4*)(src + i), b = *(const f32x4*)(src + i + 4);
+    size_t i = gt * 8;
+    for (; i + 3 * NTH * 8 < n; i += 4 * NTH * 8) {
+        f32x4 a[4], b[4];
+#pragma unroll
+        for (int u = 0; u < 4; ++u) { a[u] = __builtin_nontemporal_load((const f32x4*)(src + i + u * NTH * 8)); b[u] = __builtin_nontemporal_load((const f32x4*)(src + i + u * NTH * 8 + 4)); }
+#pragma unroll
+        for (int u = 0; u < 4; ++u) { u32x4 o; o.x = pk2(a[u][0], a[u][1]); o.y = pk2(a[u][2], a[u][3]); o.z = pk2(b[u][0], b[u][1]); o.w = pk2(b[u][2], b[u][3]); *(u32x4*)(dst + i + u * NTH * 8) = o; }
+    }
+    for (; i < n; i += NTH * 8) { const f32x4 a = *(const f32x4*)(src + i), b = *(const f32x4*)(src + i + 4);
         u32x4 o; o.x = pk2(a[0], a[1]); o.y = pk2(a[2], a[3]); o.z = pk2(b[0], b[1]); o.w = pk2(b[2], b[3]); *(u32x4*)(dst + i) = o; }
 }
 __device__ __forceinline__ void ln_row(const float* xrow, const float* __restrict__ g, const float* __restrict__ b, float* outf, bf16_t* outb, int lane) {
@@ -648,6 +675,7 @@
     tr_mat<0>(p.in[12], 256, 1024, p.in[11], WUKV, 256, 64, scr, gw, NGW, lane);
     tr_mat<0>(p.in[14], D, 1024, nullptr, WMKV, D, 64, scr, gw, NGW, lane);
     for (size_t i = gt * 8; i < (size_t)88 * D; i += NTH * 8) *(u32x4*)(WIN + (size_t)5800 * D + i) = (u32x4){0u, 0u, 0u, 0u};
+    if (gt < 32) KMAX[gt] = 0.f;
     cvt_copy(x, XB, (size_t)T * D, gt, NTH);
     cvt_copy(mem, MEMB, (size_t)NB * 256 * D, gt, NTH);
     for (size_t i = gt; i < (size_t)T * 16; i += NTH) {
@@ -688,37 +716,28 @@
         const float bfh = p.in[13][h]; float lf[16]; double loc = 0.0;
 #pragma unroll
         for (int j = 0; j < 16; ++j) { const float xx = SIDE[((size_t)b * S + 16 * tid + j) * 40 + 32 + h] + bfh; lf[j] = fminf(xx, 0.f) - log1pf(__expf(-fabsf(xx))); loc += (double)lf[j]; }
-        float kmx = 0.f;
-        for (int j = 0; j < 16; ++j) { const bf16_t* kr = FK + ((size_t)b * S + 16 * tid + j) * 640 + h * 80; float sq = 0.f;
-#pragma unroll
-            for (int c = 0; c < 8; ++c) { f32x4 k0, k1; pg8::unpack8(*(const u32x4*)(kr + 8 * c), k0, k1);
-#pragma unroll
-                for (int i = 0; i < 4; ++i) sq += k0[i] * k0[i] + k1[i] * k1[i]; }
-            kmx = fmaxf(kmx, sq); }
-#pragma unroll
-        for (int o = 1; o < 64; o <<= 1) kmx = fmaxf(kmx, __shfl_xor(kmx, o));
-        LAS float* shk = (LAS float*)(lds + 8192);
-        if (lane == 0) shk[wave] = kmx;
-        sh[tid] = loc; __syncthreads();
-        if (tid == 0) { float mk = shk[0];
-#pragma unroll
-            for (int w = 1; w < 8; ++w) mk = fmaxf(mk, shk[w]);
-            KMAX[bx] = sqrtf(mk) * 1.001f; }
-        double run = 0.0; for (int j = 0; j < tid; ++j) run += sh[j];
+        double incl = loc;
+#pragma unroll
+        for (int o = 1; o < 64; o <<= 1) { const double v = __shfl_up(incl, o); if (lane >= o) incl += v; }
+        if (lane == 63) sh[wave] = incl;
+        __syncthreads();
+        double run = incl - loc;
+        for (int w = 0; w < wave; ++w) run += sh[w];
 #pragma unroll
         for (int j = 0; j < 16; ++j) { run += (double)lf[j];
             const float f2 = (float)(run * 1.4426950408889634);
-            const unsigned h1 = f2bf(f2); const float r1 = f2 - bf2f(h1); const unsigned h2 = f2bf(r1); const float r2 = r1 - bf2f(h2); const unsigned h3 = f2bf(r2);
-            const size_t row = (size_t)b * S + 16 * tid + j; const unsigned one = 0x3f80u, z = 0u;
-            F2T[(size_t)bx * S + 16 * tid + j] = f2;
-            u32x4* qd = (u32x4*)(FQ + row * 768 + h * 96 + 64);
-            qd[0] = (u32x4){one | (one << 16), one | (h1 << 16), h2 | (h3 << 16), z}; qd[1] = (u32x4){z, z, z, z}; qd[2] = (u32x4){z, z, z, z}; qd[3] = (u32x4){z, z, z, z};
-            u32x4* kd = (u32x4*)(FK + row * 640 + h * 80 + 64);
-            const unsigned n1 = h1 ^ 0x8000u, n2 = h2 ^ 0x8000u, n3 = h3 ^ 0x8000u;
-            kd[0] = (u32x4){n1 | (n2 << 16), n3 | (one << 16), one | (one << 16), z}; kd[1] = (u32x4){z, z, z, z}; }
+            F2T[(size_t)bx * S + 16 * tid + j] = f2; }
         __syncthreads();
     }
+    float kmrun = 0.f; int curb = gw >> 13;
     for (int m = gw; m < T; m += NGW) {
+        { const int bb = m >> 13;
+          if (bb != curb) { if ((lane & 7) == 0) atomicMax((unsigned*)KMAX + curb * 8 + (lane >> 3), __float_as_uint(kmrun)); kmrun = 0.f; curb = bb; }
+          f32x4 k0, k1; pg8::unpack8(*(const u32x4*)(FK + (size_t)m * 512 + lane * 8), k0, k1); float ks = 0.f;
+#pragma unroll
+          for (int i = 0; i < 4; ++i) ks += k0[i] * k0[i] + k1[i] * k1[i];
+          ks += __shfl_xor(ks, 1); ks += __shfl_xor(ks, 2); ks += __shfl_xor(ks, 4);
+          kmrun = fmaxf(kmrun, ks); }
         f32x4 a0, a1, c0, c1; float sq = 0.f, sq2 = 0.f;
         if (lane < 48) { pg8::unpack8(*(const u32x4*)(CQ + (size_t)m * 384 + lane * 8), a0, a1);
 #pragma unroll
@@ -731,21 +750,16 @@
         if (lane < 32) *(u32x4*)(CKV + (size_t)m * 256 + lane * 8) = pg8::pack8(c0 * rkv, c1 * rkv);
         if (lane < 16) { const float x1 = SIDE[(size_t)m * 40 + lane], x2 = SIDE[(size_t)m * 40 + 16 + lane], c = RC[(size_t)m * 16 + lane], s = RSN[(size_t)m * 16 + lane];
             KR[(size_t)m * 32 + lane] = (bf16_t)f2bf(x1 * c - x2 * s); KR[(size_t)m * 32 + 16 + lane] = (bf16_t)f2bf(x2 * c + x1 * s); }
-        if (lane < 32) *(u32x4*)(MQ + (size_t)m * 768 + 512 + lane * 8) = (u32x4){0u, 0u, 0u, 0u};
-    }
-    tr_mat<0>(p.in[15], 512, D, nullptr, WBR, 768, 96, scr, gw, NGW, lane);
-    tr_mat<0>(p.in[16], 512, D, nullptr, WBR + (size_t)1024 * 768, 768, 96, scr, gw, NGW, lane);
-    tr_mat<0>(p.in[17], 512, D, nullptr, WBR + (size_t)2048 * 768, 768, 64, scr, gw, NGW, lane);
+    }
+    if ((lane & 7) == 0) atomicMax((unsigned*)KMAX + curb * 8 + (lane >> 3), __float_as_uint(kmrun));
+    tr_mat<0>(p.in[15], 512, D, nullptr, WBR, 512, 64, scr, gw, NGW, lane);
+    tr_mat<0>(p.in[16], 512, D, nullptr, WBR + (size_t)1024 * 512, 512, 64, scr, gw, NGW, lane);
+    tr_mat<0>(p.in[17], 512, D, nullptr, WBR + (size_t)2048 * 512, 512, 64, scr, gw, NGW, lane);
     tr_mat<0>(p.in[18], D, D, nullptr, WOUT, D, 64, scr, gw, NGW, lane);
-    for (size_t i = gt; i < (size_t)3 * 1024 * 32; i += NTH) {
-        const int r = (int)(i >> 5), c = (int)(i & 31); bf16_t* rowp = WBR + (size_t)r * 768;
-        const int col = (r < 2048) ? ((c >> 2) * 96 + 64 + (c & 3) * 8) : (512 + c * 8);
-        *(u32x4*)(rowp + col) = (u32x4){0u, 0u, 0u, 0u};
-    }
     __syncthreads();
     for (int u = bx; u < NB * 4 * 32; u += G) {
         const int b = u >> 7, hm = (u >> 5) & 3, qb = u & 31;
-        att::Args a{MQ + hm * 128, 768, MEMKV + hm * 128, 1024, MEMKV + hm * 128 + 64, 1024, MEMKV + 512 + hm * 128, 1024, MQ + hm * 128, 768, nullptr, nullptr, nullptr, 0.f};
+        att::Args a{MQ + hm * 128, 512, MEMKV + hm * 128, 1024, MEMKV + hm * 128 + 64, 1024, MEMKV + 512 + hm * 128, 1024, MQ + hm * 128, 512, nullptr, nullptr, nullptr, 0.f};
         att::attn_unit<8, 4, false, false, 1, false>(a, (long)b * S + qb * 256, (long)b * 256, 0, 4, lds);
     }
 #endif
@@ -754,7 +768,7 @@
     for (int u = bx; u < 512; u += G) {
         const int v = u & 255, i = u >> 8, vcu = (v & 7) * 32 + (v >> 3), bh = vcu >> 3, s = vcu & 7;
         const int qb = (i == 0) ? s : 15 - s; const int b = bh >> 3, h = bh & 7;
-        att::Args a{FQ + h * 96, 768, FK + h * 80, 640, FK + h * 80 + 64, 640, FV + h * 64, 512, FQ + h * 96, 768, nullptr, nullptr, F2T + (size_t)bh * S, KMAX[bh]};
+        att::Args a{FQ + h * 64, 512, FK + h * 64, 512, nullptr, 0, FV + h * 64, 512, FQ + h * 64, 512, nullptr, nullptr, F2T + (size_t)bh * S, sqrtf(KMAX[bh]) * 1.001f};
         att::attn_unit<5, 2, true, false, 2, true>(a, (long)b * S + qb * 512, (long)b * S, qb * 512, 8 * (qb + 1), lds);
     }
 #endif
@@ -770,13 +784,13 @@
     for (int u = bx; u < 512; u += G) {
         const int v = u & 255, i = u >> 8, vcu = (v & 7) * 32 + (v >> 3), bh = vcu >> 3, s = vcu & 7;
         const int qb = (i == 0) ? s : 15 - s; const int b = bh >> 3, h = bh & 7;
-        att::Args a{QM + h * 96, 768, KN + h * 64, 512, KR, 32, VM + h * 64, 512, SLOT0 + h * 96, 768, RC, RSN, nullptr, 0.f};
+        att::Args a{QM + h * 96, 768, KN + h * 64, 512, KR, 32, VM + h * 64, 512, SLOT0 + h * 64, 512, RC, RSN, nullptr, 0.f};
         att::attn_unit<6, 2, true, true, 2, false>(a, (long)b * S + qb * 512, (long)b * S, qb * 512, 8 * (qb + 1), lds);
     }
 #endif
     xcd_barrier(xb);
 #if (PH_MASK >> 9) & 1
-    { pg8::Gemm g{SLOT0, WBR, T, D, 768}; pg8::SegOrder so; so.init(T, D, G, bx, 3);
+    { pg8::Gemm g{SLOT0, WBR, T, D, 512}; pg8::SegOrder so; so.init(T, D, G, bx, (int)((WS_FQ - WS_SLOT0) / ATILE), (int)((WS_MQ - WS_SLOT0) / ATILE));
       pg8::EpiBranch E{GB, MG}; pg8::gemm_phase<pg8::EpiBranch, pg8::SegOrder, true>(lds, g, so, E); }
 #endif
     xcd_barrier(xb);
```
